# Optimization experiments

Hardware: AMD Instinct MI355X
Metric: run time of the kernel (lower is better)

The kernel has to match this reference:

```python
"""Hybrid diffusion / flow-matching backbone layer over latent tokens with an un-noised context prefix.

Inputs:
  x      (BATCH, SEQ, D_MODEL)      noisy latent tokens, flattened grid (row = t // GRID_W, col = t % GRID_W)
  c      (BATCH, D_MODEL)           timestep + pooled-condition vector (adaLN source for latent tokens)
  ctx    (BATCH, CTX_LEN, D_MODEL)  context tokens (plain sequence, no grid)
  c_ctx  (D_MODEL,)                 learned constant modulation vector for context tokens
  per-layer weights stacked along a leading DEPTH axis.
Output: latent stream (BATCH, SEQ, D_MODEL).

Per layer (post-norm with DeepNorm residual scaling, adaLN shift/scale/gate on every sub-layer):
  1. half-step SwiGLU FFN (residual weight 1/2)
  2. token mixing: one combined input projection feeding two parallel branches on the same input,
     A = bidirectional chunkwise mLSTM (8 heads, exponential input gate, sigmoid forget gate,
         running-max stabiliser, separate gates per direction, directions summed),
     B = Conformer convolution module (GLU -> width-31 depthwise conv along grid rows / columns ->
         LayerNorm -> swish -> pointwise projection),
     each projected to D_MODEL, merged by per-channel sigmoid gates, one output projection
  3. half-step SwiGLU FFN (residual weight 1/2)
Context tokens use the same weights, read only context; latent mLSTM scans start from the final
context states of their own direction.
"""
import jax
import jax.numpy as jnp
from jax import lax

D_MODEL = 2048
BATCH = 2
SEQ = 4096
DEPTH = 1

CTX_LEN = 256
GRID_W = 64
N_HEADS = 8
DH_QK = D_MODEL // 16
DH_V = D_MODEL // 8
D_QK = N_HEADS * DH_QK
D_V = N_HEADS * DH_V
D_CONV = D_MODEL // 2
CONV_W = 31
CONV_PAD = CONV_W // 2
D_FF = 256 * ((8 * D_MODEL // 3 + 255) // 256)
CHUNK = 128
N_GATE = 4 * N_HEADS
OFF_K = 0
OFF_V = OFF_K + D_QK
OFF_GATE = OFF_V + D_V
N_STATE_COLS = OFF_GATE + N_GATE
OFF_Q = N_STATE_COLS
OFF_O = OFF_Q + D_QK
OFF_GLU = OFF_O + D_V
OFF_MERGE = OFF_GLU + 2 * D_CONV
N_IN = OFF_MERGE + 2 * D_MODEL
DEEPNORM_ALPHA = (2.0 * DEPTH) ** 0.25
DEEPNORM_BETA = (8.0 * DEPTH) ** -0.25
FFN_RES_WEIGHT = 0.5
LN_EPS = 1e-5
M_INIT = -1e4


def layer_norm(x, g, b=None):
    xf = x.astype(jnp.float32)
    mu = jnp.mean(xf, axis=-1, keepdims=True)
    var = jnp.mean(jnp.square(xf - mu), axis=-1, keepdims=True)
    y = (xf - mu) * lax.rsqrt(var + LN_EPS) * g
    if b is not None:
        y = y + b
    return y.astype(x.dtype)


def swiglu(h, w13, w2):
    a, g = jnp.split(h @ w13, 2, axis=-1)
    return (jax.nn.silu(a) * g) @ w2


def to_heads(p, dh):
    bsz, t, _ = p.shape
    return p.reshape(bsz, t, N_HEADS, dh).transpose(0, 2, 1, 3)


def flip_t(a):
    return jnp.flip(a, axis=2)


def zero_state(bsz):
    return (jnp.zeros((bsz, N_HEADS, DH_QK, DH_V), jnp.float32),
            jnp.zeros((bsz, N_HEADS, DH_QK), jnp.float32),
            jnp.full((bsz, N_HEADS), M_INIT, jnp.float32))


def mlstm_states(k, v, li, lf, state0):
    '''Chunk-level recurrence of the stabilised mLSTM state.
    k [B,H,T,dk], v [B,H,T,dv], li (log input gate) / lf (log forget gate) [B,H,T] float32.
    state0 = (C [B,H,dk,dv], n [B,H,dk], m [B,H]).
    Returns states at the start of every chunk ([B,H,NC,...]) and the final state.'''
    bsz, nh, t, dk = k.shape
    nc = t // CHUNK
    kc = k.reshape(bsz, nh, nc, CHUNK, dk)
    vc = v.reshape(bsz, nh, nc, CHUNK, v.shape[-1])
    lic = li.reshape(bsz, nh, nc, CHUNK)
    b = jnp.cumsum(lf.reshape(bsz, nh, nc, CHUNK), axis=-1)
    g = b[..., -1]
    a = g[..., None] - b + lic
    m_loc = jnp.max(a, axis=-1)
    kw = kc * jnp.exp(a - m_loc[..., None])[..., None]
    c_in = jnp.einsum('bhcld,bhcle->bhcde', kw, vc)
    n_in = jnp.sum(kw, axis=-2)

    def step(carry, inp):
        cm, nv, m = carry
        c_i, n_i, g_i, ml_i = inp
        m_new = jnp.maximum(g_i + m, ml_i)
        s_old = jnp.exp(g_i + m - m_new)
        s_in = jnp.exp(ml_i - m_new)
        c_new = s_old[..., None, None] * cm + s_in[..., None, None] * c_i
        n_new = s_old[..., None] * nv + s_in[..., None] * n_i
        return (c_new, n_new, m_new), (cm, nv, m)

    xs = (jnp.moveaxis(c_in, 2, 0), jnp.moveaxis(n_in, 2, 0),
          jnp.moveaxis(g, 2, 0), jnp.moveaxis(m_loc, 2, 0))
    final, starts = lax.scan(step, state0, xs)
    starts = (jnp.moveaxis(starts[0], 0, 2), jnp.moveaxis(starts[1], 0, 2), jnp.moveaxis(starts[2], 0, 2))
    return starts, final


def mlstm_outputs(q, k, v, li, lf, starts):
    '''h_t = (C_t q_t) / max(|n_t . q_t|, exp(-m_t)) in chunkwise-parallel form.
    q [B,H,T,dk] (pre-scaled), starts = per-chunk start states. Returns [B,H,T,dv] float32.'''
    c0, n0, m0 = starts
    bsz, nh, t, dk = q.shape
    nc = t // CHUNK
    qc = q.reshape(bsz, nh, nc, CHUNK, dk)
    kc = k.reshape(bsz, nh, nc, CHUNK, dk)
    vc = v.reshape(bsz, nh, nc, CHUNK, v.shape[-1])
    lic = li.reshape(bsz, nh, nc, CHUNK)
    b = jnp.cumsum(lf.reshape(bsz, nh, nc, CHUNK), axis=-1)
    lower = jnp.tril(jnp.ones((CHUNK, CHUNK), dtype=bool))
    d = jnp.where(lower, b[..., :, None] - b[..., None, :] + lic[..., None, :], -jnp.inf)
    m_inter = b + m0[..., None]
    m_j = jnp.maximum(m_inter, jnp.max(d, axis=-1))
    w_intra = jnp.exp(d - m_j[..., None])
    w_inter = jnp.exp(m_inter - m_j)
    s = jnp.einsum('bhcjd,bhcsd->bhcjs', qc, kc) * w_intra
    num = (jnp.einsum('bhcjs,bhcse->bhcje', s, vc)
           + w_inter[..., None] * jnp.einsum('bhcjd,bhcde->bhcje', qc, c0))
    den = jnp.sum(s, axis=-1) + w_inter * jnp.einsum('bhcjd,bhcd->bhcj', qc, n0)
    h = num / jnp.maximum(jnp.abs(den), jnp.exp(-m_j))[..., None]
    return h.reshape(bsz, nh, t, -1)


def mlstm_direction(q, k, v, li, lf, state0):
    starts, _ = mlstm_states(k, v, li, lf, state0)
    return mlstm_outputs(q, k, v, li, lf, starts)


def state_inputs(p):
    k = to_heads(p[..., OFF_K:OFF_V], DH_QK)
    v = to_heads(p[..., OFF_V:OFF_GATE], DH_V)
    gates = p[..., OFF_GATE:N_STATE_COLS].astype(jnp.float32)
    bsz, t, _ = gates.shape
    gates = gates.reshape(bsz, t, 4, N_HEADS).transpose(2, 0, 3, 1)
    fwd = (gates[0], jax.nn.log_sigmoid(gates[1]))
    bwd = (gates[2], jax.nn.log_sigmoid(gates[3]))
    return k, v, fwd, bwd


def depthwise_conv(u, w, pad_h, pad_w):
    return lax.conv_general_dilated(u, w.astype(u.dtype), (1, 1), (pad_h, pad_w),
                                    dimension_numbers=('NHWC', 'HWIO', 'NHWC'),
                                    feature_group_count=u.shape[-1])


def depthwise_conv_grid(u, w):
    bsz, t, ch = u.shape
    rows = t // GRID_W
    half = ch // 2
    grid = u.reshape(bsz, rows, GRID_W, ch)
    yh = depthwise_conv(grid[..., :half], w[:, :half].reshape(1, CONV_W, 1, half), (0, 0), (CONV_PAD, CONV_PAD))
    yv = depthwise_conv(grid[..., half:], w[:, half:].reshape(CONV_W, 1, 1, ch - half), (CONV_PAD, CONV_PAD), (0, 0))
    return jnp.concatenate([yh, yv], axis=-1).reshape(bsz, t, ch)


def depthwise_conv_tokens(u, w):
    ch = u.shape[-1]
    y = depthwise_conv(u[:, None], w.reshape(1, CONV_W, 1, ch), (0, 0), (CONV_PAD, CONV_PAD))
    return y[:, 0]


def hybrid_layer(x, ctx, c, c_ctx, w_ada, b_ada, w_in, b_in, mh_ln_g, conv_w, conv_b,
                 conv_ln_g, conv_ln_b, w_m_out, w_c_out, w_o, ffn1_w13, ffn1_w2,
                 ffn2_w13, ffn2_w2, post_ln_g, post_ln_b, ctx_out):
    bsz = x.shape[0]
    mod_x = (jax.nn.silu(c) @ w_ada + b_ada).reshape(bsz, 3, 3, D_MODEL)
    mod_c = (jax.nn.silu(c_ctx) @ w_ada + b_ada).reshape(1, 3, 3, D_MODEL)

    def mod_in(h, sub, mod):
        return h * (1.0 + mod[:, sub, 1][:, None]) + mod[:, sub, 0][:, None]

    def residual(h, sub, out, mod, weight):
        gate = mod[:, sub, 2][:, None]
        return layer_norm(DEEPNORM_ALPHA * h + weight * gate * out, post_ln_g[sub], post_ln_b[sub])

    def mlstm_finish(h, o):
        t = h.shape[2]
        h = layer_norm(h.transpose(0, 2, 1, 3), mh_ln_g.reshape(N_HEADS, DH_V))
        h = h.reshape(h.shape[0], t, D_V).astype(o.dtype) * jax.nn.sigmoid(o)
        return h @ w_m_out

    def conv_module(glu, grid):
        a, g = jnp.split(glu, 2, axis=-1)
        u = a * jax.nn.sigmoid(g)
        y = depthwise_conv_grid(u, conv_w) if grid else depthwise_conv_tokens(u, conv_w)
        y = layer_norm(y + conv_b, conv_ln_g, conv_ln_b)
        return jax.nn.silu(y) @ w_c_out

    def merge(p, y_m, y_c):
        g_m, g_c = jnp.split(p[..., OFF_MERGE:], 2, axis=-1)
        return (jax.nn.sigmoid(g_m) * y_m + jax.nn.sigmoid(g_c) * y_c) @ w_o

    x = residual(x, 0, swiglu(mod_in(x, 0, mod_x), ffn1_w13, ffn1_w2), mod_x, FFN_RES_WEIGHT)
    ctx = residual(ctx, 0, swiglu(mod_in(ctx, 0, mod_c), ffn1_w13, ffn1_w2), mod_c, FFN_RES_WEIGHT)

    hx = mod_in(x, 1, mod_x)
    hc = mod_in(ctx, 1, mod_c)
    px = hx @ w_in + b_in
    if ctx_out:
        pc = hc @ w_in + b_in
    else:
        pc = hc @ w_in[:, :N_STATE_COLS] + b_in[:N_STATE_COLS]

    kc, vc, (li_cf, lf_cf), (li_cb, lf_cb) = state_inputs(pc)
    zero = zero_state(bsz)
    st_cf, fin_cf = mlstm_states(kc, vc, li_cf, lf_cf, zero)
    st_cb, fin_cb = mlstm_states(flip_t(kc), flip_t(vc), flip_t(li_cb), flip_t(lf_cb), zero)

    kx, vx, (li_xf, lf_xf), (li_xb, lf_xb) = state_inputs(px)
    qx = to_heads(px[..., OFF_Q:OFF_O], DH_QK) * (DH_QK ** -0.5)
    h_x = (mlstm_direction(qx, kx, vx, li_xf, lf_xf, fin_cf)
           + flip_t(mlstm_direction(flip_t(qx), flip_t(kx), flip_t(vx), flip_t(li_xb), flip_t(lf_xb), fin_cb)))
    y_m = mlstm_finish(h_x, px[..., OFF_O:OFF_GLU])
    y_c = conv_module(px[..., OFF_GLU:OFF_MERGE], True)
    x = residual(x, 1, merge(px, y_m, y_c), mod_x, 1.0)

    if ctx_out:
        qc = to_heads(pc[..., OFF_Q:OFF_O], DH_QK) * (DH_QK ** -0.5)
        h_c = (mlstm_outputs(qc, kc, vc, li_cf, lf_cf, st_cf)
               + flip_t(mlstm_outputs(flip_t(qc), flip_t(kc), flip_t(vc), flip_t(li_cb), flip_t(lf_cb), st_cb)))
        yc_m = mlstm_finish(h_c, pc[..., OFF_O:OFF_GLU])
        yc_c = conv_module(pc[..., OFF_GLU:OFF_MERGE], False)
        ctx = residual(ctx, 1, merge(pc, yc_m, yc_c), mod_c, 1.0)

    x = residual(x, 2, swiglu(mod_in(x, 2, mod_x), ffn2_w13, ffn2_w2), mod_x, FFN_RES_WEIGHT)
    if ctx_out:
        ctx = residual(ctx, 2, swiglu(mod_in(ctx, 2, mod_c), ffn2_w13, ffn2_w2), mod_c, FFN_RES_WEIGHT)
        return x, ctx
    return x, None


def setup_inputs(seed: int = 0) -> dict:
    key = jax.random.key(seed)
    ks = jax.random.split(key, 24)

    def nrm(k, shape, scale):
        return jax.random.normal(k, shape, jnp.float32) * scale

    beta = DEEPNORM_BETA
    x = nrm(ks[0], (BATCH, SEQ, D_MODEL), 1.0)
    c = nrm(ks[1], (BATCH, D_MODEL), 1.0)
    ctx = nrm(ks[2], (BATCH, CTX_LEN, D_MODEL), 1.0)
    c_ctx = nrm(ks[3], (D_MODEL,), 1.0)
    w_ada = nrm(ks[4], (DEPTH, D_MODEL, 9 * D_MODEL), D_MODEL ** -0.5)
    b_ada = nrm(ks[5], (DEPTH, 9 * D_MODEL), 0.02)
    col_scale = jnp.concatenate([jnp.ones((OFF_V,), jnp.float32),
                                 jnp.full((D_V,), beta, jnp.float32),
                                 jnp.ones((N_IN - OFF_GATE,), jnp.float32)])
    w_in = nrm(ks[6], (DEPTH, D_MODEL, N_IN), D_MODEL ** -0.5) * col_scale
    f_bias = jnp.linspace(3.0, 6.0, N_HEADS, dtype=jnp.float32)
    gate_bias = jnp.concatenate([jnp.zeros((N_HEADS,), jnp.float32), f_bias,
                                 jnp.zeros((N_HEADS,), jnp.float32), f_bias])
    b_in = nrm(ks[7], (DEPTH, N_IN), 0.02).at[:, OFF_GATE:N_STATE_COLS].add(gate_bias)
    mh_ln_g = 1.0 + nrm(ks[8], (DEPTH, D_V), 0.02)
    conv_w = nrm(ks[9], (DEPTH, CONV_W, D_CONV), CONV_W ** -0.5)
    conv_b = nrm(ks[10], (DEPTH, D_CONV), 0.02)
    conv_ln_g = 1.0 + nrm(ks[11], (DEPTH, D_CONV), 0.02)
    conv_ln_b = nrm(ks[12], (DEPTH, D_CONV), 0.02)
    w_m_out = nrm(ks[13], (DEPTH, D_V, D_MODEL), D_V ** -0.5 * beta)
    w_c_out = nrm(ks[14], (DEPTH, D_CONV, D_MODEL), D_CONV ** -0.5 * beta)
    w_o = nrm(ks[15], (DEPTH, D_MODEL, D_MODEL), D_MODEL ** -0.5 * beta)
    ffn1_w13 = nrm(ks[16], (DEPTH, D_MODEL, 2 * D_FF), D_MODEL ** -0.5 * beta)
    ffn1_w2 = nrm(ks[17], (DEPTH, D_FF, D_MODEL), D_FF ** -0.5 * beta)
    ffn2_w13 = nrm(ks[18], (DEPTH, D_MODEL, 2 * D_FF), D_MODEL ** -0.5 * beta)
    ffn2_w2 = nrm(ks[19], (DEPTH, D_FF, D_MODEL), D_FF ** -0.5 * beta)
    post_ln_g = 1.0 + nrm(ks[20], (DEPTH, 3, D_MODEL), 0.02)
    post_ln_b = nrm(ks[21], (DEPTH, 3, D_MODEL), 0.02)
    return {'x': x, 'c': c, 'ctx': ctx, 'c_ctx': c_ctx, 'w_ada': w_ada, 'b_ada': b_ada,
            'w_in': w_in, 'b_in': b_in, 'mh_ln_g': mh_ln_g, 'conv_w': conv_w, 'conv_b': conv_b,
            'conv_ln_g': conv_ln_g, 'conv_ln_b': conv_ln_b, 'w_m_out': w_m_out, 'w_c_out': w_c_out,
            'w_o': w_o, 'ffn1_w13': ffn1_w13, 'ffn1_w2': ffn1_w2, 'ffn2_w13': ffn2_w13,
            'ffn2_w2': ffn2_w2, 'post_ln_g': post_ln_g, 'post_ln_b': post_ln_b}


def reference(x, c, ctx, c_ctx, w_ada, b_ada, w_in, b_in, mh_ln_g, conv_w, conv_b, conv_ln_g,
              conv_ln_b, w_m_out, w_c_out, w_o, ffn1_w13, ffn1_w2, ffn2_w13, ffn2_w2,
              post_ln_g, post_ln_b):
    for l in range(DEPTH):
        x, ctx = hybrid_layer(x, ctx, c, c_ctx, w_ada[l], b_ada[l], w_in[l], b_in[l], mh_ln_g[l],
                              conv_w[l], conv_b[l], conv_ln_g[l], conv_ln_b[l], w_m_out[l],
                              w_c_out[l], w_o[l], ffn1_w13[l], ffn1_w2[l], ffn2_w13[l], ffn2_w2[l],
                              post_ln_g[l], post_ln_b[l], l < DEPTH - 1)
    return x
```

## Files before the change

kernel.hip:

```cpp
#include <hip/hip_runtime.h>
#include <hip/hip_cooperative_groups.h>
#include <cstdio>
#include <cstdint>
namespace cg = cooperative_groups;
namespace pg8 {
#define PG8_LAS __attribute__((address_space(3)))
typedef unsigned short bf16_t;
typedef short bf16x8 __attribute__((ext_vector_type(8)));
typedef float f32x4 __attribute__((ext_vector_type(4)));
typedef unsigned u32x4 __attribute__((ext_vector_type(4)));
constexpr int BM = 256, BK = 64, HALF = 128, HTB = HALF * BK * 2  , STAGE_BYTES = 8 * HTB, NXCD = 8, WGM = 8;

__host__ __device__ __forceinline__ int lds_byte(int r, int c) { const int st = (r >> 4) * 2 + (c >> 5), rr = r & 15, cc = c & 31, ob = rr * 64 + cc * 2; return st * 1024 + (ob ^ (((ob >> 9) & 1) << 5)); }
__host__ __device__ __forceinline__ void stage_rc(int b, int& R, int& C) { const int st = b / 1024, sb = b % 1024, swz = sb ^ (((sb >> 9) & 1) << 5); R = (st >> 1) * 16 + swz / 64; C = (st & 1) * 32 + (swz % 64) / 2; }
__host__ __device__ __forceinline__ int perm32(int rho) { const int n = rho >> 4, i = rho & 15; return 8 * (i >> 2) + 4 * n + (i & 3); }

struct Unit { int pm, pn, kp; };
struct Gemm { const bf16_t* A; const bf16_t* Bt; int M, N, K, ld; };

struct StaticOrder {
    int nM, nN, nwg, G, c;
    __host__ __device__ void init(int M, int N, int G_, int c_) { nM = M / BM; nN = N / BM; nwg = nM * nN; G = G_; c = c_; }
    __host__ __device__ bool next(int i, Unit& u) const {
        const long L = (long)i * G + c; if (L >= nwg) return false;
        int wgid = (int)L; { const int q = nwg / NXCD, r = nwg % NXCD, xcd = wgid % NXCD, off = wgid / NXCD; wgid = (xcd < r ? xcd * (q + 1) : r * (q + 1) + (xcd - r) * q) + off; }
        const int nig = WGM * nN, gid = wgid / nig, fm = gid * WGM, gsz = (nM - fm) < WGM ? (nM - fm) : WGM;
        u.pm = fm + ((wgid % nig) % gsz); u.pn = (wgid % nig) / gsz; u.kp = 0; return true;
    }
    __device__ __forceinline__ void a_ready(const Unit&) const {}
    __device__ __forceinline__ void done(const Unit&) const {}
};
__device__ __forceinline__ unsigned cvt_pk_bf16(float lo, float hi) { unsigned r; asm volatile("v_cvt_pk_bf16_f32 %0, %1, %2" : "=v"(r) : "v"(lo), "v"(hi)); return r; }
typedef float f32x2 __attribute__((ext_vector_type(2)));
template <class Epi, class Sched, bool ALIGN_EPI = false, bool SP2 = false>
__device__ __forceinline__ void gemm_phase(PG8_LAS unsigned char* lds, const Gemm g, const Sched& S, const Epi& E) {
    const int tid = threadIdx.x, wid = __builtin_amdgcn_readfirstlane(tid >> 6), lane = tid & 63, wr = wid >> 2, wc = wid & 3, fr = lane & 15, fq = lane >> 4;
    const int K = g.K, nt = K / BK;
    unsigned voffA[2], voffB[2];
#pragma unroll
    for (int i = 0; i < 2; ++i) { int R, C; stage_rc(tid * 16 + i * 8192, R, C); const int Rb = Epi::PERM ? ((R & ~31) + perm32(R & 31)) : R;
        voffA[i] = (unsigned)(R * g.ld + C) * 2u; voffB[i] = (unsigned)(Rb * g.ld + C) * 2u; }
    const size_t kstep = (size_t)(BK * 2);
    const size_t hstep = (size_t)HALF * g.ld * 2;
    const size_t tstep = 2 * hstep;
    const unsigned ldsw = (unsigned)wid * 1024u;
    const int aoff = lds_byte(wr * 64 + fr, fq * 8), boff = lds_byte(wc * 32 + fr, fq * 8);
#define PG8_SA(b, h) (((b) * 2 + (h)) * HTB)
#define PG8_SB(b, h) ((4 + (b) * 2 + (h)) * HTB)
#define PG8_STAGE(bufoff, gbase, voff) do { _Pragma("unroll") for (int _i = 0; _i < 2; ++_i) \
        __builtin_amdgcn_global_load_lds((const unsigned*)((const char*)(gbase) + (voff)[_i]), (PG8_LAS unsigned*)(lds + (bufoff) + ldsw + _i * 8192), 16, 0, 0); } while (0)
#define PG8_LDA(dst, b, h) do { _Pragma("unroll") for (int m = 0; m < 4; ++m) _Pragma("unroll") for (int k = 0; k < 2; ++k) dst[m][k] = *(const PG8_LAS bf16x8*)(lds + PG8_SA(b, h) + aoff + m * 2048 + k * 1024); } while (0)
#define PG8_LDB(dst, b, h) do { _Pragma("unroll") for (int n = 0; n < 2; ++n) _Pragma("unroll") for (int k = 0; k < 2; ++k) dst[n][k] = *(const PG8_LAS bf16x8*)(lds + PG8_SB(b, h) + boff + n * 2048 + k * 1024); } while (0)
#define PG8_MMA(ai, bj, At, Bt) do { __builtin_amdgcn_s_setprio(1); _Pragma("unroll") for (int m = 0; m < 4; ++m) _Pragma("unroll") for (int n = 0; n < 2; ++n) _Pragma("unroll") for (int k = 0; k < 2; ++k) \
        acc[ai][bj][m][n] = __builtin_amdgcn_mfma_f32_16x16x32_bf16(Bt[n][k], At[m][k], acc[ai][bj][m][n], 0, 0, 0); __builtin_amdgcn_s_setprio(0); } while (0)
#define PG8_WAIT_V(n) asm volatile("s_waitcnt vmcnt(" #n ")" ::: "memory")
#define PG8_WAIT_L(n) asm volatile("s_waitcnt lgkmcnt(" #n ")" ::: "memory")
#define PG8_BAR __builtin_amdgcn_s_barrier()
#define PG8_SCHED __builtin_amdgcn_sched_barrier(0)
    Unit cur, nxt; int ui = 0;
    if (!S.next(0, cur)) return;
    f32x4 acc[2][2][4][2];
#pragma unroll
    for (int a = 0; a < 2; ++a)
#pragma unroll
        for (int b = 0; b < 2; ++b)
#pragma unroll
            for (int m = 0; m < 4; ++m)
#pragma unroll
                for (int n = 0; n < 2; ++n) acc[a][b][m][n] = (f32x4){0.f, 0.f, 0.f, 0.f};
    bf16x8 At[4][2], B0[2][2], B1[2][2];
    const char* cA = (const char*)g.A + (size_t)cur.pm * tstep + (size_t)cur.kp * K * 2; const char* cB = (const char*)g.Bt + (size_t)cur.pn * tstep + (size_t)cur.kp * K * 2;
    S.a_ready(cur);
    if constexpr (SP2) {
        PG8_STAGE(PG8_SB(0, 0), cB, voffB); PG8_STAGE(PG8_SB(0, 1), cB + hstep, voffB); PG8_STAGE(PG8_SA(0, 0), cA, voffA); PG8_STAGE(PG8_SA(0, 1), cA + hstep, voffA);
        if (wr == 1) PG8_BAR;
        PG8_WAIT_V(2); PG8_BAR;
        PG8_STAGE(PG8_SB(1, 0), cB + kstep, voffB); PG8_STAGE(PG8_SA(1, 0), cA + kstep, voffA); PG8_STAGE(PG8_SB(1, 1), cB + hstep + kstep, voffB);
        PG8_WAIT_V(6); PG8_BAR;
    } else {
        PG8_STAGE(PG8_SB(0, 0), cB, voffB); PG8_STAGE(PG8_SA(0, 0), cA, voffA); PG8_STAGE(PG8_SB(0, 1), cB + hstep, voffB); PG8_STAGE(PG8_SA(0, 1), cA + hstep, voffA);
        if (wr == 1) PG8_BAR;
        PG8_WAIT_V(4); PG8_BAR;
        PG8_STAGE(PG8_SB(1, 0), cB + kstep, voffB); PG8_STAGE(PG8_SA(1, 0), cA + kstep, voffA); PG8_STAGE(PG8_SB(1, 1), cB + hstep + kstep, voffB);
        PG8_WAIT_V(6); PG8_BAR;
    }
    for (;;) {
        const bool has_next = S.next(ui + 1, nxt);
        const char* nA = has_next ? (const char*)g.A + (size_t)nxt.pm * tstep + (size_t)nxt.kp * K * 2 : cA; const char* nB = has_next ? (const char*)g.Bt + (size_t)nxt.pn * tstep + (size_t)nxt.kp * K * 2 : cB;
        for (int t = 0; t < nt; t += 2) {
            const bool last = (t == nt - 2);
            const char* a1 = cA + (size_t)(t + 1) * kstep;
            const char* a2 = last ? nA : cA + (size_t)(t + 2) * kstep; const char* b2 = last ? nB : cB + (size_t)(t + 2) * kstep;
            const char* a3 = a2 + kstep; const char* b3 = b2 + kstep;
            if (last && has_next) S.a_ready(nxt);
            if constexpr (SP2) {
            PG8_LDB(B0, 0, 0); PG8_LDB(B1, 0, 1); PG8_SCHED; PG8_LDA(At, 0, 0); PG8_STAGE(PG8_SA(1, 1), a1 + hstep, voffA);
            PG8_WAIT_V(8); PG8_WAIT_L(0); PG8_BAR; PG8_MMA(0, 0, At, B0); PG8_MMA(0, 1, At, B1); PG8_BAR; PG8_SCHED;
            PG8_LDA(At, 0, 1); PG8_STAGE(PG8_SB(0, 0), b2, voffB); PG8_STAGE(PG8_SB(0, 1), b2 + hstep, voffB); PG8_STAGE(PG8_SA(0, 0), a2, voffA);
            PG8_WAIT_V(8); PG8_WAIT_L(0); PG8_BAR; PG8_MMA(1, 0, At, B0); PG8_MMA(1, 1, At, B1); PG8_BAR; PG8_SCHED;
            PG8_LDB(B0, 1, 0); PG8_LDB(B1, 1, 1); PG8_SCHED; PG8_LDA(At, 1, 0); PG8_STAGE(PG8_SA(0, 1), a2 + hstep, voffA);
            PG8_WAIT_V(8); PG8_WAIT_L(0); PG8_BAR; PG8_MMA(0, 0, At, B0); PG8_MMA(0, 1, At, B1); PG8_BAR; PG8_SCHED;
            PG8_LDA(At, 1, 1); PG8_STAGE(PG8_SB(1, 0), b3, voffB); PG8_STAGE(PG8_SB(1, 1), b3 + hstep, voffB); PG8_STAGE(PG8_SA(1, 0), a3, voffA);
            PG8_WAIT_V(8); PG8_WAIT_L(0); PG8_BAR; PG8_MMA(1, 0, At, B0); PG8_MMA(1, 1, At, B1); PG8_BAR; PG8_SCHED;
            } else {
            PG8_LDB(B0, 0, 0); PG8_SCHED; PG8_LDA(At, 0, 0); PG8_STAGE(PG8_SA(1, 1), a1 + hstep, voffA);
            PG8_WAIT_L(8); PG8_BAR; PG8_WAIT_L(0); PG8_MMA(0, 0, At, B0); PG8_BAR; PG8_SCHED;
            PG8_LDB(B1, 0, 1); PG8_STAGE(PG8_SB(0, 0), b2, voffB);
            PG8_BAR; PG8_WAIT_L(0); PG8_MMA(0, 1, At, B1); PG8_BAR;
            PG8_LDA(At, 0, 1); PG8_STAGE(PG8_SA(0, 0), a2, voffA);
            PG8_BAR; PG8_WAIT_L(0); PG8_MMA(1, 0, At, B0); PG8_BAR; PG8_SCHED;
            PG8_STAGE(PG8_SB(0, 1), b2 + hstep, voffB);
            PG8_WAIT_V(6); PG8_BAR; PG8_MMA(1, 1, At, B1); PG8_BAR;
            PG8_LDB(B0, 1, 0); PG8_SCHED; PG8_LDA(At, 1, 0); PG8_STAGE(PG8_SA(0, 1), a2 + hstep, voffA);
            PG8_WAIT_L(8); PG8_BAR; PG8_WAIT_L(0); PG8_MMA(0, 0, At, B0); PG8_BAR; PG8_SCHED;
            PG8_LDB(B1, 1, 1); PG8_STAGE(PG8_SB(1, 0), b3, voffB);
            PG8_BAR; PG8_WAIT_L(0); PG8_MMA(0, 1, At, B1); PG8_BAR;
            PG8_LDA(At, 1, 1); PG8_STAGE(PG8_SA(1, 0), a3, voffA);
            PG8_BAR; PG8_WAIT_L(0); PG8_MMA(1, 0, At, B0); PG8_BAR; PG8_SCHED;
            PG8_STAGE(PG8_SB(1, 1), b3 + hstep, voffB);
            PG8_WAIT_V(6); PG8_BAR; PG8_MMA(1, 1, At, B1); PG8_BAR;
            }
        }
        if constexpr (ALIGN_EPI) { if (wr == 0) PG8_BAR; }
        if constexpr (!Epi::AFTER_DRAIN) { E(acc, cur, wr, wc, fr, fq); S.done(cur); }
        if (!has_next) break;
#pragma unroll
        for (int a = 0; a < 2; ++a)
#pragma unroll
            for (int b = 0; b < 2; ++b)
#pragma unroll
                for (int m = 0; m < 4; ++m)
#pragma unroll
                    for (int n = 0; n < 2; ++n) acc[a][b][m][n] = (f32x4){0.f, 0.f, 0.f, 0.f};
        cur = nxt; cA = nA; cB = nB; ++ui;
        if constexpr (ALIGN_EPI) { if (wr == 1) PG8_BAR; }
    }
    PG8_WAIT_V(0);
    if constexpr (!ALIGN_EPI) { if (wr == 0) PG8_BAR; }
    PG8_BAR;
    if constexpr (Epi::AFTER_DRAIN) { E.fused(acc, cur, wr, wc, fr, fq, lds, wid, lane); S.done(cur); }
#undef PG8_SA
#undef PG8_SB
#undef PG8_STAGE
#undef PG8_LDA
#undef PG8_LDB
#undef PG8_MMA
#undef PG8_WAIT_V
#undef PG8_WAIT_L
#undef PG8_BAR
#undef PG8_SCHED
}
}

using pg8::f32x4; using pg8::bf16x8; using pg8::u32x4; using pg8::bf16_t;
#define LAS __attribute__((address_space(3)))
typedef unsigned u32x2 __attribute__((ext_vector_type(2)));
typedef float f32x2v __attribute__((ext_vector_type(2)));

constexpr int D = 2048, SEQ = 4096, MX = 8192, MC = 512, MT = 8704, CTXL = 256;
constexpr int NH = 8, DQK = 1024, DV = 2048, DCONV = 1024, DFF = 5632;
constexpr int NINP = 12544;
constexpr float LN_EPS = 1e-5f, ALPHA = 1.189207115002721f  , QSCALE = 0.08838834764831845f;
constexpr int NWAVES = 8, NTHREADS = 512;

constexpr size_t MiB = 1u << 20;
constexpr size_t WS_MOD = 4096, WS_BAR = 256 * 1024, WS_BPERM = 512 * 1024;
constexpr size_t WS_W13A = 1 * MiB, WS_W2A = 45 * MiB, WS_WIN = 67 * MiB, WS_WM = 116 * MiB, WS_WC = 124 * MiB, WS_WO = 128 * MiB, WS_W13B = 136 * MiB, WS_W2B = 180 * MiB;
constexpr size_t WS_ACTA = 202 * MiB, WS_HBUF = 236 * MiB, WS_OBUF = 330 * MiB;
constexpr size_t WS_KB = 402 * MiB, WS_VB = 419 * MiB, WS_QB = 453 * MiB, WS_OB = 469 * MiB, WS_UB = 501 * MiB, WS_GM = 517 * MiB, WS_GC = 549 * MiB, WS_GATES = 581 * MiB, WS_AC = 583 * MiB;
constexpr size_t WS_END = 599 * MiB;

constexpr int LDS_BYTES = 135168;

__device__ __forceinline__ float bf2f(unsigned b) { return __uint_as_float(b << 16); }
__device__ __forceinline__ float bflo(unsigned w) { return __uint_as_float(w << 16); }
__device__ __forceinline__ float bfhi(unsigned w) { return __uint_as_float(w & 0xffff0000u); }
__device__ __forceinline__ unsigned pk2(float lo, float hi) { return pg8::cvt_pk_bf16(lo, hi); }
__device__ __forceinline__ float sigm(float x) { return __builtin_amdgcn_rcpf(1.f + __expf(-x)); }
__device__ __forceinline__ float wsum(float v) {
#pragma unroll
    for (int o = 32; o >= 1; o >>= 1) v += __shfl_xor(v, o);
    return v;
}

struct Frame {
    const float *x, *c, *ctx, *c_ctx, *w_ada, *b_ada, *w_in, *b_in, *mh_g, *conv_w, *conv_b, *conv_g, *conv_bb, *w_m, *w_c, *w_o, *f1w13, *f1w2, *f2w13, *f2w2, *pg, *pb;
    float* out; unsigned char* ws;
    float *mod, *bperm, *OBUF, *GATES;
    bf16_t *W13A, *W2A, *WIN, *WM, *WC, *WO, *W13B, *W2B, *ACTA, *HBUF, *KB, *VB, *QB, *OB, *UB, *GM, *GC, *AC;
};

struct EpiSwiGLU {
    static constexpr bool PERM = true, AFTER_DRAIN = false;
    bf16_t* H;
    __device__ __forceinline__ void operator()(const f32x4 (&acc)[2][2][4][2], const pg8::Unit& u, int wr, int wc, int fr, int fq) const {
        const int row0 = u.pm * 256 + wr * 64 + fr, col0 = u.pn * 128 + wc * 32 + 8 * fq;
#pragma unroll
        for (int ai = 0; ai < 2; ++ai)
#pragma unroll
            for (int m = 0; m < 4; ++m) {
                bf16_t* p = H + (size_t)(row0 + ai * 128 + m * 16) * DFF + col0;
                float h[8];
#pragma unroll
                for (int n = 0; n < 2; ++n)
#pragma unroll
                    for (int j = 0; j < 4; ++j) { const float a = acc[ai][0][m][n][j], g = acc[ai][1][m][n][j]; h[n * 4 + j] = a * sigm(a) * g; }
                u32x4 w; w.x = pk2(h[0], h[1]); w.y = pk2(h[2], h[3]); w.z = pk2(h[4], h[5]); w.w = pk2(h[6], h[7]);
                *(u32x4*)p = w;
            }
    }
};
struct EpiF32 {
    static constexpr bool PERM = false, AFTER_DRAIN = false;
    float* C;
    __device__ __forceinline__ void operator()(const f32x4 (&acc)[2][2][4][2], const pg8::Unit& u, int wr, int wc, int fr, int fq) const {
        const int row0 = u.pm * 256 + wr * 64 + fr, col0 = u.pn * 256 + wc * 32 + 4 * fq;
#pragma unroll
        for (int ai = 0; ai < 2; ++ai)
#pragma unroll
            for (int m = 0; m < 4; ++m) { float* rowp = C + (size_t)(row0 + ai * 128 + m * 16) * D + col0;
#pragma unroll
                for (int bj = 0; bj < 2; ++bj)
#pragma unroll
                    for (int n = 0; n < 2; ++n) *(f32x4*)(rowp + bj * 128 + n * 16) = acc[ai][bj][m][n]; }
    }
};
struct EpiGateT {
    static constexpr bool PERM = false, AFTER_DRAIN = false;
    float* T; const bf16_t* G;
    __device__ __forceinline__ void operator()(const f32x4 (&acc)[2][2][4][2], const pg8::Unit& u, int wr, int wc, int fr, int fq) const {
        const int row0 = u.pm * 256 + wr * 64 + fr, col0 = u.pn * 256 + wc * 32 + 4 * fq;
#pragma unroll
        for (int ai = 0; ai < 2; ++ai)
#pragma unroll
            for (int m = 0; m < 4; ++m) { const size_t ro = (size_t)(row0 + ai * 128 + m * 16) * D + col0;
#pragma unroll
                for (int bj = 0; bj < 2; ++bj)
#pragma unroll
                    for (int n = 0; n < 2; ++n) { const size_t o = ro + bj * 128 + n * 16; const u32x2 gv = *(const u32x2*)(G + o); const f32x4 a = acc[ai][bj][m][n];
                        f32x4 r; r[0] = a[0] * bflo(gv.x); r[1] = a[1] * bfhi(gv.x); r[2] = a[2] * bflo(gv.y); r[3] = a[3] * bfhi(gv.y); *(f32x4*)(T + o) = r; } }
    }
};
struct EpiMerge {
    static constexpr bool PERM = false, AFTER_DRAIN = false;
    const float* T; const bf16_t* G; bf16_t* O;
    __device__ __forceinline__ void operator()(const f32x4 (&acc)[2][2][4][2], const pg8::Unit& u, int wr, int wc, int fr, int fq) const {
        const int row0 = u.pm * 256 + wr * 64 + fr, col0 = u.pn * 256 + wc * 32 + 4 * fq;
#pragma unroll
        for (int ai = 0; ai < 2; ++ai)
#pragma unroll
            for (int m = 0; m < 4; ++m) { const size_t ro = (size_t)(row0 + ai * 128 + m * 16) * D + col0;
#pragma unroll
                for (int bj = 0; bj < 2; ++bj)
#pragma unroll
                    for (int n = 0; n < 2; ++n) { const size_t o = ro + bj * 128 + n * 16; const u32x2 gv = *(const u32x2*)(G + o); const f32x4 t = *(const f32x4*)(T + o); const f32x4 a = acc[ai][bj][m][n];
                        u32x2 w; w.x = pk2(a[0] * bflo(gv.x) + t[0], a[1] * bfhi(gv.x) + t[1]); w.y = pk2(a[2] * bflo(gv.y) + t[2], a[3] * bfhi(gv.y) + t[3]); *(u32x2*)(O + o) = w; } }
    }
};
struct EpiInProj {
    static constexpr bool PERM = true, AFTER_DRAIN = false;
    const float* bias; bf16_t *KB, *VB, *QB, *OB, *UB, *GM, *GC; float* GATES;
    __device__ __forceinline__ void operator()(const f32x4 (&acc)[2][2][4][2], const pg8::Unit& u, int wr, int wc, int fr, int fq) const {
        const int pn = u.pn, row0 = u.pm * 256 + wr * 64 + fr, lc0 = wc * 32 + 8 * fq;
        if (pn == 48) {
            if (wc == 0) {
                const f32x4 b0 = *(const f32x4*)(bias + 12288 + 8 * fq), b1 = *(const f32x4*)(bias + 12288 + 8 * fq + 4);
#pragma unroll
                for (int ai = 0; ai < 2; ++ai)
#pragma unroll
                    for (int m = 0; m < 4; ++m) { float* p = GATES + (size_t)(row0 + ai * 128 + m * 16) * 32 + 8 * fq;
                        *(f32x4*)p = acc[ai][0][m][0] + b0; *(f32x4*)(p + 4) = acc[ai][0][m][1] + b1; }
            }
            return;
        }
        if (pn >= 24 && pn < 32) {
            const int col = (pn - 24) * 128 + lc0;
            const f32x4 ba0 = *(const f32x4*)(bias + pn * 256 + lc0), ba1 = *(const f32x4*)(bias + pn * 256 + lc0 + 4);
            const f32x4 bg0 = *(const f32x4*)(bias + pn * 256 + 128 + lc0), bg1 = *(const f32x4*)(bias + pn * 256 + 128 + lc0 + 4);
#pragma unroll
            for (int ai = 0; ai < 2; ++ai)
#pragma unroll
                for (int m = 0; m < 4; ++m) {
                    const f32x4 a0 = acc[ai][0][m][0] + ba0, a1 = acc[ai][0][m][1] + ba1, g0 = acc[ai][1][m][0] + bg0, g1 = acc[ai][1][m][1] + bg1;
                    u32x4 w; w.x = pk2(a0[0] * sigm(g0[0]), a0[1] * sigm(g0[1])); w.y = pk2(a0[2] * sigm(g0[2]), a0[3] * sigm(g0[3]));
                    w.z = pk2(a1[0] * sigm(g1[0]), a1[1] * sigm(g1[1])); w.w = pk2(a1[2] * sigm(g1[2]), a1[3] * sigm(g1[3]));
                    *(u32x4*)(UB + (size_t)(row0 + ai * 128 + m * 16) * DCONV + col) = w;
                }
            return;
        }
        bf16_t* dst; int ldc, cb, mode;
        if (pn < 4) { dst = KB; ldc = DQK; cb = pn * 256; mode = 0; }
        else if (pn < 12) { dst = VB; ldc = DV; cb = (pn - 4) * 256; mode = 0; }
        else if (pn < 16) { dst = QB; ldc = DQK; cb = (pn - 12) * 256; mode = 1; }
        else if (pn < 24) { dst = OB; ldc = DV; cb = (pn - 16) * 256; mode = 2; }
        else if (pn < 40) { dst = GM; ldc = D; cb = (pn - 32) * 256; mode = 2; }
        else { dst = GC; ldc = D; cb = (pn - 40) * 256; mode = 2; }
#pragma unroll
        for (int bj = 0; bj < 2; ++bj) {
            const f32x4 b0 = *(const f32x4*)(bias + pn * 256 + bj * 128 + lc0), b1 = *(const f32x4*)(bias + pn * 256 + bj * 128 + lc0 + 4);
#pragma unroll
            for (int ai = 0; ai < 2; ++ai)
#pragma unroll
                for (int m = 0; m < 4; ++m) {
                    f32x4 v0 = acc[ai][bj][m][0] + b0, v1 = acc[ai][bj][m][1] + b1;
                    if (mode == 1) { v0 = v0 * QSCALE; v1 = v1 * QSCALE; }
                    if (mode == 2) {
#pragma unroll
                        for (int j = 0; j < 4; ++j) { v0[j] = sigm(v0[j]); v1[j] = sigm(v1[j]); } }
                    u32x4 w; w.x = pk2(v0[0], v0[1]); w.y = pk2(v0[2], v0[3]); w.z = pk2(v1[0], v1[1]); w.w = pk2(v1[2], v1[3]);
                    *(u32x4*)(dst + (size_t)(row0 + ai * 128 + m * 16) * ldc + cb + bj * 128 + lc0) = w;
                }
        }
    }
};
struct InProjOrder {
    pg8::StaticOrder so;
    __device__ void init(int G, int c) { so.init(MX, NINP, G, c); }
    __device__ bool next(int i, pg8::Unit& u) const {
        if (so.next(i, u)) return true;
        const long L = (long)i * so.G + so.c - so.nwg; if (L >= 26) return false;
        const int j = (int)L % 13; u.pm = 32 + (int)L / 13; u.pn = j < 12 ? j : 48; u.kp = 0; return true;
    }
    __device__ __forceinline__ void a_ready(const pg8::Unit&) const {}
    __device__ __forceinline__ void done(const pg8::Unit&) const {}
};

constexpr int CTX_KSPLIT = 11;
struct CtxSplitOrder {
    int G, c;
    __device__ bool next(int i, pg8::Unit& u) const {
        const long L = (long)i * G + c; if (L >= 16 * CTX_KSPLIT) return false;
        const int t = (int)L / CTX_KSPLIT; u.kp = (int)L % CTX_KSPLIT; u.pm = 32 + (t >> 3); u.pn = t & 7; return true;
    }
    __device__ __forceinline__ void a_ready(const pg8::Unit&) const {}
    __device__ __forceinline__ void done(const pg8::Unit&) const {}
};
struct EpiPart {
    static constexpr bool PERM = false, AFTER_DRAIN = false;
    float* P;
    __device__ __forceinline__ void operator()(const f32x4 (&acc)[2][2][4][2], const pg8::Unit& u, int wr, int wc, int fr, int fq) const {
        const int row0 = (u.pm - 32) * 256 + wr * 64 + fr, col0 = u.pn * 256 + wc * 32 + 4 * fq;
        float* base = P + (size_t)u.kp * MC * D;
#pragma unroll
        for (int ai = 0; ai < 2; ++ai)
#pragma unroll
            for (int m = 0; m < 4; ++m) { float* rowp = base + (size_t)(row0 + ai * 128 + m * 16) * D + col0;
#pragma unroll
                for (int bj = 0; bj < 2; ++bj)
#pragma unroll
                    for (int n = 0; n < 2; ++n) *(f32x4*)(rowp + bj * 128 + n * 16) = acc[ai][bj][m][n]; }
    }
};

__device__ __forceinline__ int map_col(int mode, int n) {
    if (mode == 0) return n;
    if (mode == 1) { const int t = n >> 8, i = n & 255; return i < 128 ? 128 * t + i : DFF + 128 * t + (i - 128); }
    if (n < 3072) return n;
    if (n < 4096) return 3104 + (n - 3072);
    if (n < 6144) return 4128 + (n - 4096);
    if (n < 8192) { const int t = (n - 6144) >> 8, i = (n - 6144) & 255; return i < 128 ? 6176 + 128 * t + i : 6176 + 1024 + 128 * t + (i - 128); }
    if (n < 12288) return 8224 + (n - 8192);
    if (n < 12320) return 3072 + (n - 12288);
    return -1;
}
__device__ __forceinline__ void adaln_group(const Frame& F, int grp, LAS unsigned char* lds) {
    LAS float* sc = (LAS float*)lds;
    LAS float* red = (LAS float*)(lds + 3 * 2048 * 4);
    const int tid = threadIdx.x;
    for (int i = tid; i < 3 * 2048; i += NTHREADS) { const int r = i >> 11, k = i & 2047; const float v = r < 2 ? F.c[r * 2048 + k] : F.c_ctx[k]; sc[i] = v * (1.f / (1.f + expf(-v))); }
    __syncthreads();
    const int c4 = tid % 18, kg = tid / 18, n0 = grp * 72 + c4 * 4;
    f32x4 a0 = {0.f, 0.f, 0.f, 0.f}, a1 = a0, a2 = a0;
    if (kg < 28) {
        const float* wp = F.w_ada + n0;
        int k = kg;
        for (; k + 28 * 7 < 2048; k += 28 * 8) {
            f32x4 wv[8];
#pragma unroll
            for (int u = 0; u < 8; ++u) wv[u] = __builtin_nontemporal_load((const f32x4*)(wp + (size_t)(k + 28 * u) * (9 * D)));
#pragma unroll
            for (int u = 0; u < 8; ++u) { const int kk = k + 28 * u; a0 += wv[u] * sc[kk]; a1 += wv[u] * sc[2048 + kk]; a2 += wv[u] * sc[4096 + kk]; }
        }
        for (; k < 2048; k += 28) { const f32x4 w = __builtin_nontemporal_load((const f32x4*)(wp + (size_t)k * (9 * D))); a0 += w * sc[k]; a1 += w * sc[2048 + k]; a2 += w * sc[4096 + k]; }
        LAS float* p = red + (kg * 18 + c4) * 12;
        *(LAS f32x4*)p = a0; *(LAS f32x4*)(p + 4) = a1; *(LAS f32x4*)(p + 8) = a2;
    }
    __syncthreads();
    if (tid < 216) {
        const int cc = tid / 12, e = tid % 12, r = e >> 2, j = e & 3; float s = 0.f;
        for (int g = 0; g < 28; ++g) s += red[(g * 18 + cc) * 12 + e];
        const int n = grp * 72 + cc * 4 + j;
        F.mod[r * (9 * D) + n] = s + F.b_ada[n];
    }
    __syncthreads();
}
__device__ __forceinline__ void cvt_tile(const float* W, int Nsrc, bf16_t* Bt, int K, int k0, int n0, int mode) {
    const int tid = threadIdx.x, n4 = tid & 63, kgrp = tid >> 6;
    const int n = n0 + 4 * n4, src = map_col(mode, n), kb = k0 + 8 * kgrp;
    f32x4 v[8];
    if (src >= 0) {
#pragma unroll
        for (int i = 0; i < 8; ++i) v[i] = __builtin_nontemporal_load((const f32x4*)(W + (size_t)(kb + i) * Nsrc + src));
    } else {
#pragma unroll
        for (int i = 0; i < 8; ++i) v[i] = (f32x4){0.f, 0.f, 0.f, 0.f};
    }
#pragma unroll
    for (int c = 0; c < 4; ++c) { u32x4 w; w.x = pk2(v[0][c], v[1][c]); w.y = pk2(v[2][c], v[3][c]); w.z = pk2(v[4][c], v[5][c]); w.w = pk2(v[6][c], v[7][c]);
        *(u32x4*)(Bt + (size_t)(n + c) * K + kb) = w; }
}
__device__ __forceinline__ void p0_prep(const Frame& F, LAS unsigned char* lds) {
    for (int g = blockIdx.x; g < 256; g += gridDim.x) adaln_group(F, g, lds);
    for (int i = blockIdx.x * NTHREADS + threadIdx.x; i < NINP; i += gridDim.x * NTHREADS) { const int s = map_col(2, i); F.bperm[i] = s >= 0 ? F.b_in[s] : 0.f; }
    constexpr int T0 = 1408, T1 = 704, T2 = 1568, T3 = 256, T4 = 128, T5 = 256, T6 = 1408, T7 = 704, TT = T0 + T1 + T2 + T3 + T4 + T5 + T6 + T7;
    for (int T = blockIdx.x; T < TT; T += gridDim.x) {
        int t = T; const float* W; bf16_t* Bt; int Nsrc, K, Np, mode;
        if (t < T0) { W = F.f1w13; Bt = F.W13A; Nsrc = 2 * DFF; K = D; Np = 2 * DFF; mode = 1; }
        else if ((t -= T0) < T1) { W = F.f1w2; Bt = F.W2A; Nsrc = D; K = DFF; Np = D; mode = 0; }
        else if ((t -= T1) < T2) { W = F.w_in; Bt = F.WIN; Nsrc = 12320; K = D; Np = NINP; mode = 2; }
        else if ((t -= T2) < T3) { W = F.w_m; Bt = F.WM; Nsrc = D; K = DV; Np = D; mode = 0; }
        else if ((t -= T3) < T4) { W = F.w_c; Bt = F.WC; Nsrc = D; K = DCONV; Np = D; mode = 0; }
        else if ((t -= T4) < T5) { W = F.w_o; Bt = F.WO; Nsrc = D; K = D; Np = D; mode = 0; }
        else if ((t -= T5) < T6) { W = F.f2w13; Bt = F.W13B; Nsrc = 2 * DFF; K = D; Np = 2 * DFF; mode = 1; }
        else { t -= T6; W = F.f2w2; Bt = F.W2B; Nsrc = D; K = DFF; Np = D; mode = 0; }
        const int ntn = Np / 256, tn = t % ntn, tk = t / ntn;
        cvt_tile(W, Nsrc, Bt, K, tk * 64, tn * 256, mode);
    }
}

__device__ __forceinline__ void store_modin(const f32x4 (&y)[8], const float* modr, int sub, bf16_t* arow, int lane) {
    const float* shift = modr + (sub * 3 + 0) * D; const float* scale = modr + (sub * 3 + 1) * D;
#pragma unroll
    for (int i = 0; i < 8; ++i) { const int idx = (i * 64 + lane) * 4; const f32x4 s = *(const f32x4*)(scale + idx), sh = *(const f32x4*)(shift + idx);
        const f32x4 o = y[i] * (s + 1.f) + sh; u32x2 w; w.x = pk2(o[0], o[1]); w.y = pk2(o[2], o[3]); *(u32x2*)(arow + idx) = w; }
}
__device__ __forceinline__ void p_modin0(const Frame& F) {
    const int lane = threadIdx.x & 63, wv = threadIdx.x >> 6;
    for (int row = blockIdx.x * NWAVES + wv; row < MT; row += gridDim.x * NWAVES) {
        const float* src = row < MX ? F.x + (size_t)row * D : F.ctx + (size_t)(row - MX) * D;
        const int r = row < MX ? row >> 12 : 2;
        f32x4 y[8];
#pragma unroll
        for (int i = 0; i < 8; ++i) y[i] = *(const f32x4*)(src + (i * 64 + lane) * 4);
        store_modin(y, F.mod + r * 9 * D, 0, F.ACTA + (size_t)row * D, lane);
    }
}
template <int SUB> __device__ __forceinline__ void p_residual(const Frame& F, float weight, int nrows, const float* PART) {
    const int lane = threadIdx.x & 63, wv = threadIdx.x >> 6;
    for (int row = blockIdx.x * NWAVES + wv; row < nrows; row += gridDim.x * NWAVES) {
        const bool isx = row < MX;
        const float* xin = isx ? ((SUB == 0 ? F.x : (const float*)F.out) + (size_t)row * D) : F.ctx + (size_t)(row - MX) * D;
        const int r = isx ? row >> 12 : 2;
        const float* modr = F.mod + r * 9 * D; const float* gate = modr + (SUB * 3 + 2) * D;
        const float* orow = F.OBUF + (size_t)row * D; const float* lg = F.pg + SUB * D; const float* lb = F.pb + SUB * D;
        f32x4 v[8]; float s = 0.f;
#pragma unroll
        for (int i = 0; i < 8; ++i) { const int idx = (i * 64 + lane) * 4; const f32x4 xv = *(const f32x4*)(xin + idx), gv = *(const f32x4*)(gate + idx); f32x4 ov;
            if (isx) ov = *(const f32x4*)(orow + idx);
            else { ov = (f32x4){0.f, 0.f, 0.f, 0.f};
#pragma unroll
                for (int p = 0; p < CTX_KSPLIT; ++p) ov += *(const f32x4*)(PART + ((size_t)p * MC + (row - MX)) * D + idx); }
            v[i] = xv * ALPHA + (gv * weight) * ov; s += (v[i][0] + v[i][1]) + (v[i][2] + v[i][3]); }
        const float mean = wsum(s) * (1.f / D); float q = 0.f;
#pragma unroll
        for (int i = 0; i < 8; ++i) { v[i] = v[i] - mean; q += (v[i][0] * v[i][0] + v[i][1] * v[i][1]) + (v[i][2] * v[i][2] + v[i][3] * v[i][3]); }
        const float rstd = rsqrtf(wsum(q) * (1.f / D) + LN_EPS);
#pragma unroll
        for (int i = 0; i < 8; ++i) { const int idx = (i * 64 + lane) * 4; v[i] = v[i] * rstd * *(const f32x4*)(lg + idx) + *(const f32x4*)(lb + idx);
            if (isx) *(f32x4*)(F.out + (size_t)row * D + idx) = v[i]; }
        if (SUB < 2) store_modin(v, modr, SUB + 1, F.ACTA + (size_t)row * D, lane);
    }
}
__device__ __forceinline__ void p_headnorm(const Frame& F, const float* HF0, const float* HF1) {
    const int lane = threadIdx.x & 63, wv = threadIdx.x >> 6;
    for (int row = blockIdx.x * NWAVES + wv; row < MX; row += gridDim.x * NWAVES) {
#pragma unroll
        for (int hh = 0; hh < NH; ++hh) {
            const size_t o = (size_t)row * DV + hh * 256 + lane * 4;
            f32x4 v = *(const f32x4*)(HF0 + o) + *(const f32x4*)(HF1 + o);
            const float mean = wsum((v[0] + v[1]) + (v[2] + v[3])) * (1.f / 256.f);
            v = v - mean;
            const float rstd = rsqrtf(wsum((v[0] * v[0] + v[1] * v[1]) + (v[2] * v[2] + v[3] * v[3])) * (1.f / 256.f) + LN_EPS);
            const f32x4 g = *(const f32x4*)(F.mh_g + hh * 256 + lane * 4); const u32x2 so = *(const u32x2*)(F.OB + o);
            v = v * rstd * g;
            u32x2 w; w.x = pk2(v[0] * bflo(so.x), v[1] * bfhi(so.x)); w.y = pk2(v[2] * bflo(so.y), v[3] * bfhi(so.y));
            *(u32x2*)(F.ACTA + o) = w;
        }
    }
}

constexpr int LP = 136;
constexpr int L_Q = 0, L_K = 34816, L_KT = 69632, L_VT = 104448, L_CT = 117504, L_ARR = 130560;
__device__ __forceinline__ float logsig(float x) { return fminf(x, 0.f) - log1pf(expf(-fabsf(x))); }
__device__ __forceinline__ int chunk_row0(int cc, int dir, int b) { if (cc < 2) { const int ci = dir ? 1 - cc : cc; return MX + b * CTXL + ci * 128; } const int xi = dir ? 33 - cc : cc - 2; return b * SEQ + xi * 128; }
__device__ __forceinline__ unsigned short hsel(const u32x4& v, int i) { const unsigned w = (i >> 1) == 0 ? v.x : (i >> 1) == 1 ? v.y : (i >> 1) == 2 ? v.z : v.w; return (unsigned short)((i & 1) ? (w >> 16) : (w & 0xffffu)); }

__device__ __forceinline__ void mlstm_unit(const Frame& F, int unit, LAS unsigned char* lds, float* HF0, float* HF1) {
    const int tid = threadIdx.x, lane = tid & 63, w = __builtin_amdgcn_readfirstlane(tid >> 6), l15 = lane & 15, q = lane >> 4;
    const int dir = unit >> 7, b = (unit >> 6) & 1, h = (unit >> 3) & 7, sl = unit & 7;
    LAS bf16_t* sQ = (LAS bf16_t*)(lds + L_Q); LAS bf16_t* sK = (LAS bf16_t*)(lds + L_K); LAS bf16_t* sKt = (LAS bf16_t*)(lds + L_KT);
    LAS bf16_t* sVt = (LAS bf16_t*)(lds + L_VT); LAS bf16_t* sCt = (LAS bf16_t*)(lds + L_CT);
    LAS float* sU = (LAS float*)(lds + L_ARR); LAS float* sM = sU + 128; LAS float* sB = sU + 256; LAS float* sW = sU + 384; LAS float* sS = sU + 512;
    float* HF = dir ? HF1 : HF0;
    for (int i = tid; i < 16 * LP; i += NTHREADS) sVt[32 * LP + i] = (i < LP) ? (bf16_t)0x3F80 : (bf16_t)0;
    for (int i = tid; i < 48 * LP; i += NTHREADS) sCt[i] = 0;
    f32x4 accC[3];
#pragma unroll
    for (int nt = 0; nt < 3; ++nt) accC[nt] = (f32x4){0.f, 0.f, 0.f, 0.f};
    float m_run = -1e4f;
    const int rg = tid >> 4, cgp = tid & 15;
    u32x4 kreg[4], qreg[4]; unsigned vreg[4]; float gi[2], gf[2];
    const int kcol = h * 128 + 8 * cgp, vcol = h * 256 + sl * 32 + 2 * cgp, gcol = dir * 16 + h;
#pragma unroll
    for (int r = 0; r < 4; ++r) qreg[r] = (u32x4){0u, 0u, 0u, 0u};
    gi[0] = gi[1] = gf[0] = gf[1] = 0.f;
#define ML_LOAD(cc) do { const int _r0 = chunk_row0((cc), dir, b); \
        _Pragma("unroll") for (int r = 0; r < 4; ++r) { const int j = 4 * rg + r; const size_t row = (size_t)(_r0 + (dir ? 127 - j : j)); \
            kreg[r] = *(const u32x4*)(F.KB + row * DQK + kcol); if ((cc) >= 2) qreg[r] = *(const u32x4*)(F.QB + row * DQK + kcol); vreg[r] = *(const unsigned*)(F.VB + row * DV + vcol); } \
        if (w == 0) { _Pragma("unroll") for (int e = 0; e < 2; ++e) { const int j = 2 * lane + e; const size_t row = (size_t)(_r0 + (dir ? 127 - j : j)); gi[e] = F.GATES[row * 32 + gcol]; gf[e] = F.GATES[row * 32 + gcol + 8]; } } } while (0)
    ML_LOAD(0);
    for (int cc = 0; cc < 34; ++cc) {
        const bool isx = cc >= 2;
        const int row0 = chunk_row0(cc, dir, b);
#pragma unroll
        for (int r = 0; r < 4; ++r) { *(LAS u32x4*)(sK + (4 * rg + r) * LP + 8 * cgp) = kreg[r]; if (isx) *(LAS u32x4*)(sQ + (4 * rg + r) * LP + 8 * cgp) = qreg[r]; }
#pragma unroll
        for (int i = 0; i < 8; ++i) { const int d = 8 * cgp + i; u32x2 wv; wv.x = (unsigned)hsel(kreg[0], i) | ((unsigned)hsel(kreg[1], i) << 16); wv.y = (unsigned)hsel(kreg[2], i) | ((unsigned)hsel(kreg[3], i) << 16);
            *(LAS u32x2*)(sKt + d * LP + 8 * ((rg >> 1) ^ (cgp & 7)) + 4 * (rg & 1)) = wv; }
#pragma unroll
        for (int i = 0; i < 2; ++i) { const int e = 2 * cgp + i; u32x2 wv;
            wv.x = (i ? (vreg[0] >> 16) : (vreg[0] & 0xffffu)) | ((i ? (vreg[1] >> 16) : (vreg[1] & 0xffffu)) << 16);
            wv.y = (i ? (vreg[2] >> 16) : (vreg[2] & 0xffffu)) | ((i ? (vreg[3] >> 16) : (vreg[3] & 0xffffu)) << 16);
            *(LAS u32x2*)(sVt + e * LP + 4 * rg) = wv; }
        if (w == 0) {
            const float lf0 = logsig(gf[0]), lf1 = logsig(gf[1]), p = lf0 + lf1; float incl = p;
#pragma unroll
            for (int o = 1; o < 64; o <<= 1) { const float t = __shfl_up(incl, o); if (lane >= o) incl += t; }
            const float b0 = incl - p + lf0, b1 = incl, u0 = gi[0] - b0, u1 = gi[1] - b1;
            float im = fmaxf(u0, u1);
#pragma unroll
            for (int o = 1; o < 64; o <<= 1) { const float t = __shfl_up(im, o); if (lane >= o) im = fmaxf(im, t); }
            float ex = __shfl_up(im, 1); if (lane == 0) ex = -INFINITY;
            const float pm0 = fmaxf(ex, u0), pm1 = fmaxf(pm0, u1);
            const float g = __shfl(b1, 63), pml = __shfl(pm1, 63);
            const float Ml = fmaxf(m_run, pml);
            sU[2 * lane] = u0; sU[2 * lane + 1] = u1; sM[2 * lane] = fmaxf(m_run, pm0); sM[2 * lane + 1] = fmaxf(m_run, pm1);
            sB[2 * lane] = b0; sB[2 * lane + 1] = b1; sW[2 * lane] = expf(u0 - Ml); sW[2 * lane + 1] = expf(u1 - Ml);
            if (lane == 0) { sS[0] = expf(m_run - Ml); sS[1] = m_run; }
            m_run = g + Ml;
        }
        if (cc + 1 < 34) ML_LOAD(cc + 1);
        __syncthreads();
        if (isx) {
            bf16x8 qf[4];
#pragma unroll
            for (int ks = 0; ks < 4; ++ks) qf[ks] = *(const LAS bf16x8*)(sQ + (16 * w + l15) * LP + 32 * ks + 8 * q);
            f32x4 accO[3];
#pragma unroll
            for (int nt = 0; nt < 3; ++nt) accO[nt] = (f32x4){0.f, 0.f, 0.f, 0.f};
#pragma unroll
            for (int ks = 0; ks < 4; ++ks)
#pragma unroll
                for (int nt = 0; nt < 3; ++nt) { const bf16x8 bfr = *(const LAS bf16x8*)(sCt + (16 * nt + l15) * LP + 32 * ks + 8 * q); accO[nt] = __builtin_amdgcn_mfma_f32_16x16x32_bf16(qf[ks], bfr, accO[nt], 0, 0, 0); }
            const float m_old = sS[1];
#pragma unroll
            for (int i = 0; i < 4; ++i) { const float wi = __expf(m_old - sM[16 * w + 4 * q + i]);
#pragma unroll
                for (int nt = 0; nt < 3; ++nt) accO[nt][i] *= wi; }
            const float Mj = sM[16 * w + l15];
            for (int mt = 0; mt <= w; ++mt) {
                f32x4 s = (f32x4){0.f, 0.f, 0.f, 0.f};
#pragma unroll
                for (int ks = 0; ks < 4; ++ks) { const bf16x8 a = *(const LAS bf16x8*)(sK + (16 * mt + l15) * LP + 32 * ks + 8 * q); s = __builtin_amdgcn_mfma_f32_16x16x32_bf16(a, qf[ks], s, 0, 0, 0); }
                const f32x4 uu = *(const LAS f32x4*)(sU + 16 * mt + 4 * q);
                float pv[4];
#pragma unroll
                for (int i = 0; i < 4; ++i) { const float e = s[i] * __expf(uu[i] - Mj); pv[i] = (mt == w && (4 * q + i) > l15) ? 0.f : e; }
                u32x2 wv; wv.x = pk2(pv[0], pv[1]); wv.y = pk2(pv[2], pv[3]);
                *(LAS u32x2*)(sQ + (16 * w + l15) * LP + 16 * mt + 4 * q) = wv;
            }
            if (!(w & 1)) { u32x2 z; z.x = 0u; z.y = 0u; *(LAS u32x2*)(sQ + (16 * w + l15) * LP + 16 * (w + 1) + 4 * q) = z; }
            const int nks = (w >> 1) + 1;
            for (int ks = 0; ks < nks; ++ks) {
                const bf16x8 a = *(const LAS bf16x8*)(sQ + (16 * w + l15) * LP + 32 * ks + 8 * q);
#pragma unroll
                for (int nt = 0; nt < 3; ++nt) { const bf16x8 bfr = *(const LAS bf16x8*)(sVt + (16 * nt + l15) * LP + 32 * ks + 8 * q); accO[nt] = __builtin_amdgcn_mfma_f32_16x16x32_bf16(a, bfr, accO[nt], 0, 0, 0); }
            }
#pragma unroll
            for (int i = 0; i < 4; ++i) {
                const int j = 16 * w + 4 * q + i;
                const float den = __shfl(accO[2][i], lane & 48);
                const float dd = fmaxf(fabsf(den), __expf(-(sB[j] + sM[j]))), inv = 1.f / dd;
                float* hp = HF + (size_t)(row0 + (dir ? 127 - j : j)) * DV + h * 256 + sl * 32 + l15;
                hp[0] = accO[0][i] * inv; hp[16] = accO[1][i] * inv;
            }
        }
        {
            const float decay = sS[0];
#pragma unroll
            for (int nt = 0; nt < 3; ++nt) accC[nt] = accC[nt] * decay;
            const int d = 16 * w + l15;
#pragma unroll
            for (int ks = 0; ks < 4; ++ks) {
                const u32x4 kv = *(const LAS u32x4*)(sKt + d * LP + 8 * ((4 * ks + q) ^ ((d >> 3) & 7)));
                const f32x4 w0 = *(const LAS f32x4*)(sW + 32 * ks + 8 * q), w1 = *(const LAS f32x4*)(sW + 32 * ks + 8 * q + 4);
                u32x4 av; av.x = pk2(bflo(kv.x) * w0[0], bfhi(kv.x) * w0[1]); av.y = pk2(bflo(kv.y) * w0[2], bfhi(kv.y) * w0[3]);
                av.z = pk2(bflo(kv.z) * w1[0], bfhi(kv.z) * w1[1]); av.w = pk2(bflo(kv.w) * w1[2], bfhi(kv.w) * w1[3]);
                const bf16x8 a = __builtin_bit_cast(bf16x8, av);
#pragma unroll
                for (int nt = 0; nt < 3; ++nt) { const bf16x8 bfr = *(const LAS bf16x8*)(sVt + (16 * nt + l15) * LP + 32 * ks + 8 * q); accC[nt] = __builtin_amdgcn_mfma_f32_16x16x32_bf16(a, bfr, accC[nt], 0, 0, 0); }
            }
        }
        __syncthreads();
#pragma unroll
        for (int nt = 0; nt < 3; ++nt) { u32x2 wv; wv.x = pk2(accC[nt][0], accC[nt][1]); wv.y = pk2(accC[nt][2], accC[nt][3]); *(LAS u32x2*)(sCt + (16 * nt + l15) * LP + 16 * w + 4 * q) = wv; }
    }
#undef ML_LOAD
    __syncthreads();
}

__device__ __forceinline__ void conv_unit(const Frame& F, int unit, LAS unsigned char* lds) {
    const int tid = threadIdx.x, lane = tid & 63, wv = tid >> 6, c0 = 2 * tid;
    const int b = unit >> 7, r = (unit >> 1) & 63, half = unit & 1;
    const bf16_t* U = F.UB + (size_t)(b * SEQ) * DCONV + c0;
    float y0[32], y1[32];
#pragma unroll
    for (int j = 0; j < 32; ++j) { y0[j] = 0.f; y1[j] = 0.f; }
    if (tid < 256) {
        float w0[31], w1[31];
#pragma unroll
        for (int k = 0; k < 31; ++k) { const f32x2v ww = *(const f32x2v*)(F.conv_w + k * DCONV + c0); w0[k] = ww.x; w1[k] = ww.y; }
#pragma unroll
        for (int i = 0; i < 62; ++i) {
            const int col = half * 32 - 15 + i; float u0 = 0.f, u1 = 0.f;
            if (col >= 0 && col < 64) { const unsigned v = *(const unsigned*)(U + (size_t)(r * 64 + col) * DCONV); u0 = bflo(v); u1 = bfhi(v); }
#pragma unroll
            for (int j = 0; j < 32; ++j) { const int k = i - j; if (k >= 0 && k <= 30) { y0[j] += w0[k] * u0; y1[j] += w1[k] * u1; } }
        }
    } else {
        for (int k = 0; k < 31; ++k) {
            const int rr = r + k - 15; if (rr < 0 || rr >= 64) continue;
            const f32x2v ww = *(const f32x2v*)(F.conv_w + k * DCONV + c0);
            const bf16_t* up = U + (size_t)(rr * 64 + half * 32) * DCONV;
#pragma unroll
            for (int j = 0; j < 32; ++j) { const unsigned v = *(const unsigned*)(up + (size_t)j * DCONV); y0[j] += ww.x * bflo(v); y1[j] += ww.y * bfhi(v); }
        }
    }
    const f32x2v cb = *(const f32x2v*)(F.conv_b + c0);
    LAS float* red = (LAS float*)lds;
    LAS float* stat = red + 512;
#pragma unroll
    for (int j = 0; j < 32; ++j) {
        y0[j] += cb.x; y1[j] += cb.y;
        const float s1 = wsum(y0[j] + y1[j]), s2 = wsum(y0[j] * y0[j] + y1[j] * y1[j]);
        if (lane == 0) { red[wv * 64 + j] = s1; red[wv * 64 + 32 + j] = s2; }
    }
    __syncthreads();
    if (tid < 32) { float a = 0.f, q = 0.f;
#pragma unroll
        for (int g = 0; g < 8; ++g) { a += red[g * 64 + tid]; q += red[g * 64 + 32 + tid]; }
        const float mean = a * (1.f / DCONV), var = fmaxf(q * (1.f / DCONV) - mean * mean, 0.f);
        stat[2 * tid] = mean; stat[2 * tid + 1] = rsqrtf(var + LN_EPS); }
    __syncthreads();
    const f32x2v lg = *(const f32x2v*)(F.conv_g + c0), lb = *(const f32x2v*)(F.conv_bb + c0);
    bf16_t* ap = F.AC + (size_t)(b * SEQ + r * 64 + half * 32) * DCONV + c0;
#pragma unroll
    for (int j = 0; j < 32; ++j) {
        const float mean = stat[2 * j], rstd = stat[2 * j + 1];
        const float a0 = (y0[j] - mean) * rstd * lg.x + lb.x, a1 = (y1[j] - mean) * rstd * lg.y + lb.y;
        *(unsigned*)(ap + (size_t)j * DCONV) = pk2(a0 * sigm(a0), a1 * sigm(a1));
    }
    __syncthreads();
}

typedef unsigned v4u_unused __attribute__((ext_vector_type(4)));
#define XB_TMO      128
#define XB_XCNT(j)  (256  + 64 * (j))
#define XB_XSUB(j)  (1280 + 64 * (j))
#define XB_XGEN(j)  (2304 + 64 * (j))
#define XB_TOP      3328
#define XB_TOPGEN   3392
#define XCD_BAR_WORDS 3456
#define XB_SPIN_CAP (1u << 18)

__device__ __forceinline__ unsigned xb_ld(unsigned* p)              { return __hip_atomic_load(p, __ATOMIC_RELAXED, __HIP_MEMORY_SCOPE_AGENT); }
__device__ __forceinline__ unsigned xb_add(unsigned* p, unsigned v) { return __hip_atomic_fetch_add(p, v, __ATOMIC_RELAXED, __HIP_MEMORY_SCOPE_AGENT); }
__device__ __forceinline__ unsigned xb_xcc_id() { return (unsigned)__builtin_amdgcn_s_getreg((3 << 11) | 20) & 0xFu; }
#define XB_SPIN(cond, bar) do { unsigned _sp = 0; while (cond) { __builtin_amdgcn_s_sleep(1); \
    if ((++_sp & 255u) == 0u) { if (xb_ld(&(bar)[XB_TMO])) break; if (_sp > XB_SPIN_CAP) { atomicAdd(&(bar)[XB_TMO], 1u); break; } } } } while (0)

struct XcdBarrier {
    unsigned* bar; unsigned x;
    volatile LAS unsigned* st;
};

__device__ __forceinline__ XcdBarrier xcd_barrier_post(unsigned* bar, volatile LAS unsigned* st) {
    XcdBarrier b; b.bar = bar; b.x = xb_xcc_id(); b.st = st;
    if (threadIdx.x == 0) (void)xb_add(&bar[XB_XCNT(b.x)], 1u);
    return b;
}
__device__ __forceinline__ void xcd_barrier_complete(unsigned* bar, unsigned x, unsigned& nloc, unsigned& nx) {
    const unsigned G = gridDim.x * gridDim.y * gridDim.z;
    unsigned sum, cnt, mine, sp = 0u;
    for (;;) {
        sum = 0u; cnt = 0u; mine = 0u;
#pragma unroll
        for (unsigned j = 0; j < 16; ++j) { const unsigned c = xb_ld(&bar[XB_XCNT(j)]); sum += c; cnt += (c > 0u) ? 1u : 0u; mine = (j == x) ? c : mine; }
        if (sum == G) break;
        __builtin_amdgcn_s_sleep(1);
        if ((++sp & 255u) == 0u) { if (xb_ld(&bar[XB_TMO])) break; if (sp > XB_SPIN_CAP) { atomicAdd(&bar[XB_TMO], 1u); break; } }
    }
    nloc = mine > 0u ? mine : 1u; nx = cnt > 0u ? cnt : 1u;
}

__device__ __forceinline__ void xcd_barrier(const XcdBarrier& b) {
    asm volatile("s_waitcnt vmcnt(0)" ::: "memory");
    __syncthreads();
    if (threadIdx.x == 0) {
        unsigned* bar = b.bar;
        __builtin_amdgcn_s_waitcnt(0);
        unsigned nloc = b.st[0], nx = b.st[1];
        if (nloc == 0u) { xcd_barrier_complete(bar, b.x, nloc, nx); b.st[0] = nloc; b.st[1] = nx; }
        const unsigned old = xb_add(&bar[XB_XSUB(b.x)], 1u);
        const unsigned gen = old / nloc;
        if (old + 1u == (gen + 1u) * nloc) {
            __builtin_amdgcn_fence(__ATOMIC_RELEASE, "agent");
            asm volatile("s_waitcnt vmcnt(0)" ::: "memory");
            const unsigned og = xb_add(&bar[XB_TOP], 1u);
            const unsigned tg = og / nx;
            if (og + 1u == (tg + 1u) * nx) xb_add(&bar[XB_TOPGEN], 1u);
            else XB_SPIN(xb_ld(&bar[XB_TOPGEN]) == tg, bar);
            __builtin_amdgcn_fence(__ATOMIC_ACQUIRE, "agent");
            xb_add(&bar[XB_XGEN(b.x)], 1u);
            asm volatile("s_waitcnt vmcnt(0)" ::: "memory");
        } else {
            XB_SPIN(xb_ld(&bar[XB_XGEN(b.x)]) == gen, bar);
            __builtin_amdgcn_fence(__ATOMIC_ACQUIRE, "agent");
            asm volatile("s_waitcnt vmcnt(0)" ::: "memory");
        }
    }
    __syncthreads();
}


struct Args { const float* in[22]; float* out; unsigned char* ws; int ph_lo, ph_hi; };
constexpr int N_PHASES = 14;

__global__ void __launch_bounds__(NTHREADS, 2) hybrid_fwd(Args args) {
    extern __shared__ __attribute__((aligned(16))) unsigned char lds_raw[];
    LAS unsigned char* lds = (LAS unsigned char*)lds_raw;
    cg::grid_group grid = cg::this_grid();
    Frame F;
    F.x = args.in[0]; F.c = args.in[1]; F.ctx = args.in[2]; F.c_ctx = args.in[3]; F.w_ada = args.in[4]; F.b_ada = args.in[5]; F.w_in = args.in[6]; F.b_in = args.in[7];
    F.mh_g = args.in[8]; F.conv_w = args.in[9]; F.conv_b = args.in[10]; F.conv_g = args.in[11]; F.conv_bb = args.in[12]; F.w_m = args.in[13]; F.w_c = args.in[14]; F.w_o = args.in[15];
    F.f1w13 = args.in[16]; F.f1w2 = args.in[17]; F.f2w13 = args.in[18]; F.f2w2 = args.in[19]; F.pg = args.in[20]; F.pb = args.in[21];
    F.out = args.out; unsigned char* ws = args.ws; F.ws = ws;
    F.mod = (float*)(ws + WS_MOD); F.bperm = (float*)(ws + WS_BPERM); F.OBUF = (float*)(ws + WS_OBUF); F.GATES = (float*)(ws + WS_GATES);
    F.W13A = (bf16_t*)(ws + WS_W13A); F.W2A = (bf16_t*)(ws + WS_W2A); F.WIN = (bf16_t*)(ws + WS_WIN); F.WM = (bf16_t*)(ws + WS_WM); F.WC = (bf16_t*)(ws + WS_WC); F.WO = (bf16_t*)(ws + WS_WO);
    F.W13B = (bf16_t*)(ws + WS_W13B); F.W2B = (bf16_t*)(ws + WS_W2B); F.ACTA = (bf16_t*)(ws + WS_ACTA); F.HBUF = (bf16_t*)(ws + WS_HBUF);
    F.KB = (bf16_t*)(ws + WS_KB); F.VB = (bf16_t*)(ws + WS_VB); F.QB = (bf16_t*)(ws + WS_QB); F.OB = (bf16_t*)(ws + WS_OB); F.UB = (bf16_t*)(ws + WS_UB);
    F.GM = (bf16_t*)(ws + WS_GM); F.GC = (bf16_t*)(ws + WS_GC); F.AC = (bf16_t*)(ws + WS_AC);
    float* PART = (float*)(ws + WS_GM); float* HF0 = (float*)(ws + WS_HBUF); float* HF1 = (float*)(ws + WS_OBUF); float* TB = (float*)(ws + WS_HBUF); bf16_t* MB = (bf16_t*)(ws + WS_VB);
    const int lo = args.ph_lo, hi = args.ph_hi, G = gridDim.x, bx = blockIdx.x;
#define IN(k) (lo <= (k) && (k) < hi)
#ifndef PROBE_SYNC
#define PROBE_SYNC 1
#endif
    XcdBarrier xbar; xbar.bar = (unsigned*)(ws + WS_BAR); xbar.x = 0; xbar.st = (volatile LAS unsigned*)(lds + LDS_BYTES - 64);
    if (threadIdx.x < 2) xbar.st[threadIdx.x] = 0u;
    __syncthreads();
    xbar = xcd_barrier_post((unsigned*)(ws + WS_BAR), (volatile LAS unsigned*)(lds + LDS_BYTES - 64));
#define SEAM(k) do { if (IN(k) && IN((k) + 1)) { for (int _s = 0; _s < PROBE_SYNC; ++_s) { if ((k) == 0) grid.sync(); else xcd_barrier(xbar); } } } while (0)

#ifndef PROBE_P0
#define PROBE_P0 1
#endif
    if (IN(0)) { for (int rep = 0; rep < PROBE_P0; ++rep) p0_prep(F, lds); } SEAM(0);
    if (IN(1)) { p_modin0(F); } SEAM(1);
    if (IN(2)) {
        pg8::Gemm g{F.ACTA, F.W13A, MT, 2 * DFF, D, D}; pg8::StaticOrder S; S.init(MT, 2 * DFF, G, bx); EpiSwiGLU E{F.HBUF};
        pg8::gemm_phase<EpiSwiGLU, pg8::StaticOrder, true, true>(lds, g, S, E); } SEAM(2);
    if (IN(3)) {
        { pg8::Gemm g{F.HBUF, F.W2A, MX, D, DFF, DFF}; pg8::StaticOrder S; S.init(MX, D, G, bx); EpiF32 E{F.OBUF};
          pg8::gemm_phase<EpiF32, pg8::StaticOrder, true, true>(lds, g, S, E); }
        { pg8::Gemm g{F.HBUF, F.W2A, MT, D, DFF / CTX_KSPLIT, DFF}; CtxSplitOrder S; S.G = G; S.c = bx; EpiPart E{PART};
          pg8::gemm_phase<EpiPart, CtxSplitOrder, true, true>(lds, g, S, E); } } SEAM(3);
#ifndef PROBE_P4
#define PROBE_P4 1
#endif
    if (IN(4)) { for (int rep = 0; rep < PROBE_P4; ++rep) p_residual<0>(F, 0.5f, MT, PART); } SEAM(4);
    if (IN(5)) {
        pg8::Gemm g{F.ACTA, F.WIN, MT, NINP, D, D}; InProjOrder S; S.init(G, bx);
        EpiInProj E{F.bperm, F.KB, F.VB, F.QB, F.OB, F.UB, F.GM, F.GC, F.GATES};
        pg8::gemm_phase<EpiInProj, InProjOrder, true, true>(lds, g, S, E); } SEAM(5);
    if (IN(6)) {
#ifndef PROBE_MLSTM
#define PROBE_MLSTM 1
#endif
#ifndef PROBE_CONV
#define PROBE_CONV 1
#endif
        for (int rep = 0; rep < PROBE_MLSTM; ++rep) for (int u = bx; u < 256; u += G) mlstm_unit(F, (u & 31) * 8 + (u >> 5), lds, HF0, HF1);
        for (int rep = 0; rep < PROBE_CONV; ++rep) for (int u = bx; u < 256; u += G) conv_unit(F, u, lds);
    } SEAM(6);
    if (IN(7)) { p_headnorm(F, HF0, HF1); } SEAM(7);
    if (IN(8)) {
        { pg8::Gemm g{F.AC, F.WC, MX, D, DCONV, DCONV}; pg8::StaticOrder S; S.init(MX, D, G, bx); EpiGateT E{TB, F.GC};
          pg8::gemm_phase<EpiGateT, pg8::StaticOrder, true, true>(lds, g, S, E); }
        { pg8::Gemm g{F.ACTA, F.WM, MX, D, DV, DV}; pg8::StaticOrder S; S.init(MX, D, G, bx); EpiMerge E{TB, F.GM, MB};
          pg8::gemm_phase<EpiMerge, pg8::StaticOrder, true, true>(lds, g, S, E); } } SEAM(8);
    if (IN(9)) {
        pg8::Gemm g{MB, F.WO, MX, D, D, D}; pg8::StaticOrder S; S.init(MX, D, G, bx); EpiF32 E{F.OBUF};
        pg8::gemm_phase<EpiF32, pg8::StaticOrder, true, true>(lds, g, S, E); } SEAM(9);
    if (IN(10)) { p_residual<1>(F, 1.0f, MX, PART); } SEAM(10);
    if (IN(11)) {
        pg8::Gemm g{F.ACTA, F.W13B, MX, 2 * DFF, D, D}; pg8::StaticOrder S; S.init(MX, 2 * DFF, G, bx); EpiSwiGLU E{F.HBUF};
        pg8::gemm_phase<EpiSwiGLU, pg8::StaticOrder, true, true>(lds, g, S, E); } SEAM(11);
    if (IN(12)) {
        pg8::Gemm g{F.HBUF, F.W2B, MX, D, DFF, DFF}; pg8::StaticOrder S; S.init(MX, D, G, bx); EpiF32 E{F.OBUF};
        pg8::gemm_phase<EpiF32, pg8::StaticOrder, true, true>(lds, g, S, E); } SEAM(12);
    if (IN(13)) { p_residual<2>(F, 0.5f, MX, PART); }
#undef IN
#undef SEAM
}

#ifndef MK_ONE_LAUNCH
#define MK_ONE_LAUNCH 1
#endif
extern "C" void kernel_launch(void* const* d_in, const int* in_sizes, int n_in, void* d_out, int out_size, void* d_ws, size_t ws_size, hipStream_t stream) {
    static int grid = 0;
    if (grid == 0) {
        if (n_in != 22 || out_size != MX * D || ws_size < WS_END) { fprintf(stderr, "kernel_launch: unexpected shapes (n_in %d out %d ws %zu, need %zu)\n", n_in, out_size, ws_size, (size_t)WS_END); grid = -1; return; }
        int dev = 0, cus = 0, per_cu = 0;
        (void)hipGetDevice(&dev); (void)hipDeviceGetAttribute(&cus, hipDeviceAttributeMultiprocessorCount, dev);
        if (hipFuncSetAttribute((const void*)hybrid_fwd, hipFuncAttributeMaxDynamicSharedMemorySize, LDS_BYTES) != hipSuccess) { fprintf(stderr, "kernel_launch: hipFuncSetAttribute failed\n"); grid = -1; return; }
        if (hipOccupancyMaxActiveBlocksPerMultiprocessor(&per_cu, (const void*)hybrid_fwd, NTHREADS, LDS_BYTES) != hipSuccess || per_cu < 1) { fprintf(stderr, "kernel_launch: occupancy query says %d\n", per_cu); (void)hipGetLastError(); per_cu = 1; }
        grid = cus * per_cu; if (grid > 256) grid = 256;
    }
    if (grid < 0) return;
    Args a{};
    for (int i = 0; i < 22; ++i) a.in[i] = (const float*)d_in[i];
    a.out = (float*)d_out; a.ws = (unsigned char*)d_ws;
    if (hipMemsetAsync((char*)d_ws + WS_BAR, 0, XCD_BAR_WORDS * 4, stream) != hipSuccess) { fprintf(stderr, "kernel_launch: memset of the barrier words failed\n"); return; }
#if MK_ONE_LAUNCH
    a.ph_lo = 0; a.ph_hi = N_PHASES;
    void* kargs[] = {&a};
    const hipError_t e = hipLaunchCooperativeKernel((const void*)hybrid_fwd, dim3(grid), dim3(NTHREADS), kargs, (size_t)LDS_BYTES, stream);
    if (e != hipSuccess) fprintf(stderr, "kernel_launch: cooperative launch failed: %s (grid %d)\n", hipGetErrorString(e), grid);
#else
    for (int p = 0; p < N_PHASES; ++p) { a.ph_lo = p; a.ph_hi = p + 1; hipLaunchKernelGGL(hybrid_fwd, dim3(grid), dim3(NTHREADS), LDS_BYTES, stream, a); }
#endif
}
```

Baseline: 2.320 ms.

## Fuse conv and mLSTM merge projections into one K-chained GEMM per tile

Phase 8 now runs the conv-branch and mLSTM-branch output projections as a single chained accumulation per output tile. The conv part is rescaled by the ratio of the two gates in the epilogue, then the mLSTM part accumulates on top, so the fp32 intermediate buffer write and read are dropped. Phase 3 folds the context split-K down-projection into the latent GEMM's schedule, removing one phase-internal tail. The gate-ratio rescale divides by a sigmoid gate, which adds some numerical risk. Workspace aliasing was changed and several probe macros were added.

```diff
diff --git a/kernel.hip b/kernel.hip
--- a/kernel.hip
+++ b/kernel.hip
@@ -15,8 +15,8 @@
 __host__ __device__ __forceinline__ void stage_rc(int b, int& R, int& C) { const int st = b / 1024, sb = b % 1024, swz = sb ^ (((sb >> 9) & 1) << 5); R = (st >> 1) * 16 + swz / 64; C = (st & 1) * 32 + (swz % 64) / 2; }
 __host__ __device__ __forceinline__ int perm32(int rho) { const int n = rho >> 4, i = rho & 15; return 8 * (i >> 2) + 4 * n + (i & 3); }
 
-struct Unit { int pm, pn, kp; };
-struct Gemm { const bf16_t* A; const bf16_t* Bt; int M, N, K, ld; };
+struct Unit { int pm, pn, kp, nt, g, keep, orow; };
+struct Gemm { const bf16_t* A; const bf16_t* Bt; int M, N, K, ld; const bf16_t* A1; const bf16_t* Bt1; };
 
 struct StaticOrder {
     int nM, nN, nwg, G, c;
@@ -25,7 +25,7 @@
         const long L = (long)i * G + c; if (L >= nwg) return false;
         int wgid = (int)L; { const int q = nwg / NXCD, r = nwg % NXCD, xcd = wgid % NXCD, off = wgid / NXCD; wgid = (xcd < r ? xcd * (q + 1) : r * (q + 1) + (xcd - r) * q) + off; }
         const int nig = WGM * nN, gid = wgid / nig, fm = gid * WGM, gsz = (nM - fm) < WGM ? (nM - fm) : WGM;
-        u.pm = fm + ((wgid % nig) % gsz); u.pn = (wgid % nig) / gsz; u.kp = 0; return true;
+        u.pm = fm + ((wgid % nig) % gsz); u.pn = (wgid % nig) / gsz; u.kp = 0; u.nt = 0; u.g = 0; u.keep = 0; u.orow = u.pm * BM; return true;
     }
     __device__ __forceinline__ void a_ready(const Unit&) const {}
     __device__ __forceinline__ void done(const Unit&) const {}
@@ -69,7 +69,7 @@
 #pragma unroll
                 for (int n = 0; n < 2; ++n) acc[a][b][m][n] = (f32x4){0.f, 0.f, 0.f, 0.f};
     bf16x8 At[4][2], B0[2][2], B1[2][2];
-    const char* cA = (const char*)g.A + (size_t)cur.pm * tstep + (size_t)cur.kp * K * 2; const char* cB = (const char*)g.Bt + (size_t)cur.pn * tstep + (size_t)cur.kp * K * 2;
+    const char* cA = (const char*)(cur.g ? g.A1 : g.A) + (size_t)cur.pm * tstep + (size_t)cur.kp * 2; const char* cB = (const char*)(cur.g ? g.Bt1 : g.Bt) + (size_t)cur.pn * tstep + (size_t)cur.kp * 2;
     S.a_ready(cur);
     if constexpr (SP2) {
         PG8_STAGE(PG8_SB(0, 0), cB, voffB); PG8_STAGE(PG8_SB(0, 1), cB + hstep, voffB); PG8_STAGE(PG8_SA(0, 0), cA, voffA); PG8_STAGE(PG8_SA(0, 1), cA + hstep, voffA);
@@ -86,9 +86,10 @@
     }
     for (;;) {
         const bool has_next = S.next(ui + 1, nxt);
-        const char* nA = has_next ? (const char*)g.A + (size_t)nxt.pm * tstep + (size_t)nxt.kp * K * 2 : cA; const char* nB = has_next ? (const char*)g.Bt + (size_t)nxt.pn * tstep + (size_t)nxt.kp * K * 2 : cB;
-        for (int t = 0; t < nt; t += 2) {
-            const bool last = (t == nt - 2);
+        const char* nA = has_next ? (const char*)(nxt.g ? g.A1 : g.A) + (size_t)nxt.pm * tstep + (size_t)nxt.kp * 2 : cA; const char* nB = has_next ? (const char*)(nxt.g ? g.Bt1 : g.Bt) + (size_t)nxt.pn * tstep + (size_t)nxt.kp * 2 : cB;
+        const int ntc = cur.nt > 0 ? cur.nt : nt;
+        for (int t = 0; t < ntc; t += 2) {
+            const bool last = (t == ntc - 2);
             const char* a1 = cA + (size_t)(t + 1) * kstep;
             const char* a2 = last ? nA : cA + (size_t)(t + 2) * kstep; const char* b2 = last ? nB : cB + (size_t)(t + 2) * kstep;
             const char* a3 = a2 + kstep; const char* b3 = b2 + kstep;
@@ -124,6 +125,7 @@
         if constexpr (ALIGN_EPI) { if (wr == 0) PG8_BAR; }
         if constexpr (!Epi::AFTER_DRAIN) { E(acc, cur, wr, wc, fr, fq); S.done(cur); }
         if (!has_next) break;
+        if (!cur.keep) {
 #pragma unroll
         for (int a = 0; a < 2; ++a)
 #pragma unroll
@@ -132,6 +134,7 @@
                 for (int m = 0; m < 4; ++m)
 #pragma unroll
                     for (int n = 0; n < 2; ++n) acc[a][b][m][n] = (f32x4){0.f, 0.f, 0.f, 0.f};
+        }
         cur = nxt; cA = nA; cB = nB; ++ui;
         if constexpr (ALIGN_EPI) { if (wr == 1) PG8_BAR; }
     }
@@ -210,11 +213,27 @@
             }
     }
 };
+struct EpiNull {
+    static constexpr bool PERM = true, AFTER_DRAIN = false;
+    float* C;
+    __device__ __forceinline__ void operator()(const f32x4 (&acc)[2][2][4][2], const pg8::Unit& u, int wr, int wc, int fr, int fq) const {
+        float s = 0.f;
+#pragma unroll
+        for (int ai = 0; ai < 2; ++ai)
+#pragma unroll
+            for (int bj = 0; bj < 2; ++bj)
+#pragma unroll
+                for (int m = 0; m < 4; ++m)
+#pragma unroll
+                    for (int n = 0; n < 2; ++n) s += acc[ai][bj][m][n][0] + acc[ai][bj][m][n][1] + acc[ai][bj][m][n][2] + acc[ai][bj][m][n][3];
+        if (s == 1.2345678e30f) C[u.pm] = s;
+    }
+};
 struct EpiF32 {
     static constexpr bool PERM = false, AFTER_DRAIN = false;
     float* C;
     __device__ __forceinline__ void operator()(const f32x4 (&acc)[2][2][4][2], const pg8::Unit& u, int wr, int wc, int fr, int fq) const {
-        const int row0 = u.pm * 256 + wr * 64 + fr, col0 = u.pn * 256 + wc * 32 + 4 * fq;
+        const int row0 = u.orow + wr * 64 + fr, col0 = u.pn * 256 + wc * 32 + 4 * fq;
 #pragma unroll
         for (int ai = 0; ai < 2; ++ai)
 #pragma unroll
@@ -223,38 +242,6 @@
                 for (int bj = 0; bj < 2; ++bj)
 #pragma unroll
                     for (int n = 0; n < 2; ++n) *(f32x4*)(rowp + bj * 128 + n * 16) = acc[ai][bj][m][n]; }
-    }
-};
-struct EpiGateT {
-    static constexpr bool PERM = false, AFTER_DRAIN = false;
-    float* T; const bf16_t* G;
-    __device__ __forceinline__ void operator()(const f32x4 (&acc)[2][2][4][2], const pg8::Unit& u, int wr, int wc, int fr, int fq) const {
-        const int row0 = u.pm * 256 + wr * 64 + fr, col0 = u.pn * 256 + wc * 32 + 4 * fq;
-#pragma unroll
-        for (int ai = 0; ai < 2; ++ai)
-#pragma unroll
-            for (int m = 0; m < 4; ++m) { const size_t ro = (size_t)(row0 + ai * 128 + m * 16) * D + col0;
-#pragma unroll
-                for (int bj = 0; bj < 2; ++bj)
-#pragma unroll
-                    for (int n = 0; n < 2; ++n) { const size_t o = ro + bj * 128 + n * 16; const u32x2 gv = *(const u32x2*)(G + o); const f32x4 a = acc[ai][bj][m][n];
-                        f32x4 r; r[0] = a[0] * bflo(gv.x); r[1] = a[1] * bfhi(gv.x); r[2] = a[2] * bflo(gv.y); r[3] = a[3] * bfhi(gv.y); *(f32x4*)(T + o) = r; } }
-    }
-};
-struct EpiMerge {
-    static constexpr bool PERM = false, AFTER_DRAIN = false;
-    const float* T; const bf16_t* G; bf16_t* O;
-    __device__ __forceinline__ void operator()(const f32x4 (&acc)[2][2][4][2], const pg8::Unit& u, int wr, int wc, int fr, int fq) const {
-        const int row0 = u.pm * 256 + wr * 64 + fr, col0 = u.pn * 256 + wc * 32 + 4 * fq;
-#pragma unroll
-        for (int ai = 0; ai < 2; ++ai)
-#pragma unroll
-            for (int m = 0; m < 4; ++m) { const size_t ro = (size_t)(row0 + ai * 128 + m * 16) * D + col0;
-#pragma unroll
-                for (int bj = 0; bj < 2; ++bj)
-#pragma unroll
-                    for (int n = 0; n < 2; ++n) { const size_t o = ro + bj * 128 + n * 16; const u32x2 gv = *(const u32x2*)(G + o); const f32x4 t = *(const f32x4*)(T + o); const f32x4 a = acc[ai][bj][m][n];
-                        u32x2 w; w.x = pk2(a[0] * bflo(gv.x) + t[0], a[1] * bfhi(gv.x) + t[1]); w.y = pk2(a[2] * bflo(gv.y) + t[2], a[3] * bfhi(gv.y) + t[3]); *(u32x2*)(O + o) = w; } }
     }
 };
 struct EpiInProj {
@@ -319,36 +306,60 @@
     __device__ bool next(int i, pg8::Unit& u) const {
         if (so.next(i, u)) return true;
         const long L = (long)i * so.G + so.c - so.nwg; if (L >= 26) return false;
-        const int j = (int)L % 13; u.pm = 32 + (int)L / 13; u.pn = j < 12 ? j : 48; u.kp = 0; return true;
+        const int j = (int)L % 13; u.pm = 32 + (int)L / 13; u.pn = j < 12 ? j : 48; u.kp = 0; u.nt = 0; u.g = 0; u.keep = 0; u.orow = u.pm * 256; return true;
     }
     __device__ __forceinline__ void a_ready(const pg8::Unit&) const {}
     __device__ __forceinline__ void done(const pg8::Unit&) const {}
 };
 
 constexpr int CTX_KSPLIT = 11;
-struct CtxSplitOrder {
-    int G, c;
+struct FfnDownOrder {
+    pg8::StaticOrder so;
+    __device__ void init(int G, int c) { so.init(MX, D, G, c); }
     __device__ bool next(int i, pg8::Unit& u) const {
-        const long L = (long)i * G + c; if (L >= 16 * CTX_KSPLIT) return false;
-        const int t = (int)L / CTX_KSPLIT; u.kp = (int)L % CTX_KSPLIT; u.pm = 32 + (t >> 3); u.pn = t & 7; return true;
+        if (so.next(i, u)) return true;
+        const long L = (long)i * so.G + so.c - so.nwg; if (L >= 16 * CTX_KSPLIT) return false;
+        const int t = (int)L / CTX_KSPLIT, p = (int)L % CTX_KSPLIT; u.kp = p * (DFF / CTX_KSPLIT); u.pm = 32 + (t >> 3); u.pn = t & 7; u.nt = DFF / CTX_KSPLIT / 64; u.g = 0; u.keep = 0; u.orow = MX + p * MC + (t >> 3) * 256; return true;
     }
     __device__ __forceinline__ void a_ready(const pg8::Unit&) const {}
     __device__ __forceinline__ void done(const pg8::Unit&) const {}
 };
-struct EpiPart {
-    static constexpr bool PERM = false, AFTER_DRAIN = false;
-    float* P;
-    __device__ __forceinline__ void operator()(const f32x4 (&acc)[2][2][4][2], const pg8::Unit& u, int wr, int wc, int fr, int fq) const {
-        const int row0 = (u.pm - 32) * 256 + wr * 64 + fr, col0 = u.pn * 256 + wc * 32 + 4 * fq;
-        float* base = P + (size_t)u.kp * MC * D;
+struct MergeOrder {
+    pg8::StaticOrder so;
+    __device__ void init(int G, int c) { so.init(MX, D, G, c); }
+    __device__ bool next(int i, pg8::Unit& u) const {
+        if (!so.next(i >> 1, u)) return false;
+        if (i & 1) { u.g = 1; u.nt = DV / 64; u.keep = 0; } else { u.g = 0; u.nt = DCONV / 64; u.keep = 1; }
+        return true;
+    }
+    __device__ __forceinline__ void a_ready(const pg8::Unit&) const {}
+    __device__ __forceinline__ void done(const pg8::Unit&) const {}
+};
+struct EpiMerge2 {
+    static constexpr bool PERM = true, AFTER_DRAIN = false;
+    const bf16_t* GC; const bf16_t* GM; bf16_t* O;
+    __device__ __forceinline__ void operator()(f32x4 (&acc)[2][2][4][2], const pg8::Unit& u, int wr, int wc, int fr, int fq) const {
+        const int row0 = u.pm * 256 + wr * 64 + fr, col0 = u.pn * 256 + wc * 32 + 8 * fq;
 #pragma unroll
         for (int ai = 0; ai < 2; ++ai)
 #pragma unroll
-            for (int m = 0; m < 4; ++m) { float* rowp = base + (size_t)(row0 + ai * 128 + m * 16) * D + col0;
-#pragma unroll
-                for (int bj = 0; bj < 2; ++bj)
-#pragma unroll
-                    for (int n = 0; n < 2; ++n) *(f32x4*)(rowp + bj * 128 + n * 16) = acc[ai][bj][m][n]; }
+            for (int m = 0; m < 4; ++m)
+#pragma unroll
+                for (int bj = 0; bj < 2; ++bj) {
+                    const size_t o = (size_t)(row0 + ai * 128 + m * 16) * D + col0 + bj * 128;
+                    const u32x4 gm = *(const u32x4*)(GM + o);
+                    float g[8]; g[0] = bflo(gm.x); g[1] = bfhi(gm.x); g[2] = bflo(gm.y); g[3] = bfhi(gm.y); g[4] = bflo(gm.z); g[5] = bfhi(gm.z); g[6] = bflo(gm.w); g[7] = bfhi(gm.w);
+                    if (u.g == 0) {
+                        const u32x4 gc = *(const u32x4*)(GC + o);
+                        float c[8]; c[0] = bflo(gc.x); c[1] = bfhi(gc.x); c[2] = bflo(gc.y); c[3] = bfhi(gc.y); c[4] = bflo(gc.z); c[5] = bfhi(gc.z); c[6] = bflo(gc.w); c[7] = bfhi(gc.w);
+#pragma unroll
+                        for (int j = 0; j < 4; ++j) { acc[ai][bj][m][0][j] *= c[j] / g[j]; acc[ai][bj][m][1][j] *= c[4 + j] / g[4 + j]; }
+                    } else {
+                        const f32x4 a0 = acc[ai][bj][m][0], a1 = acc[ai][bj][m][1];
+                        u32x4 w; w.x = pk2(a0[0] * g[0], a0[1] * g[1]); w.y = pk2(a0[2] * g[2], a0[3] * g[3]); w.z = pk2(a1[0] * g[4], a1[1] * g[5]); w.w = pk2(a1[2] * g[6], a1[3] * g[7]);
+                        *(u32x4*)(O + o) = w;
+                    }
+                }
     }
 };
 
@@ -394,7 +405,7 @@
     }
     __syncthreads();
 }
-__device__ __forceinline__ void cvt_tile(const float* W, int Nsrc, bf16_t* Bt, int K, int k0, int n0, int mode) {
+__device__ __forceinline__ void cvt_tile(const float* W, int Nsrc, bf16_t* Bt, int ldb, int k0, int n0, int mode) {
     const int tid = threadIdx.x, n4 = tid & 63, kgrp = tid >> 6;
     const int n = n0 + 4 * n4, src = map_col(mode, n), kb = k0 + 8 * kgrp;
     f32x4 v[8];
@@ -407,7 +418,7 @@
     }
 #pragma unroll
     for (int c = 0; c < 4; ++c) { u32x4 w; w.x = pk2(v[0][c], v[1][c]); w.y = pk2(v[2][c], v[3][c]); w.z = pk2(v[4][c], v[5][c]); w.w = pk2(v[6][c], v[7][c]);
-        *(u32x4*)(Bt + (size_t)(n + c) * K + kb) = w; }
+        *(u32x4*)(Bt + (size_t)(n + c) * ldb + kb) = w; }
 }
 __device__ __forceinline__ void p0_prep(const Frame& F, LAS unsigned char* lds) {
     for (int g = blockIdx.x; g < 256; g += gridDim.x) adaln_group(F, g, lds);
@@ -424,7 +435,7 @@
         else if ((t -= T5) < T6) { W = F.f2w13; Bt = F.W13B; Nsrc = 2 * DFF; K = D; Np = 2 * DFF; mode = 1; }
         else { t -= T6; W = F.f2w2; Bt = F.W2B; Nsrc = D; K = DFF; Np = D; mode = 0; }
         const int ntn = Np / 256, tn = t % ntn, tk = t / ntn;
-        cvt_tile(W, Nsrc, Bt, K, tk * 64, tn * 256, mode);
+        cvt_tile(W, Nsrc, Bt, (Bt == F.WC) ? D : K, tk * 64, tn * 256, mode);
     }
 }
 
@@ -471,7 +482,7 @@
         if (SUB < 2) store_modin(v, modr, SUB + 1, F.ACTA + (size_t)row * D, lane);
     }
 }
-__device__ __forceinline__ void p_headnorm(const Frame& F, const float* HF0, const float* HF1) {
+__device__ __forceinline__ void p_headnorm(const Frame& F, const float* HF0, const float* HF1, bf16_t* AM) {
     const int lane = threadIdx.x & 63, wv = threadIdx.x >> 6;
     for (int row = blockIdx.x * NWAVES + wv; row < MX; row += gridDim.x * NWAVES) {
 #pragma unroll
@@ -484,7 +495,7 @@
             const f32x4 g = *(const f32x4*)(F.mh_g + hh * 256 + lane * 4); const u32x2 so = *(const u32x2*)(F.OB + o);
             v = v * rstd * g;
             u32x2 w; w.x = pk2(v[0] * bflo(so.x), v[1] * bfhi(so.x)); w.y = pk2(v[2] * bflo(so.y), v[3] * bfhi(so.y));
-            *(u32x2*)(F.ACTA + o) = w;
+            *(u32x2*)(AM + o) = w;
         }
     }
 }
@@ -495,12 +506,30 @@
 __device__ __forceinline__ int chunk_row0(int cc, int dir, int b) { if (cc < 2) { const int ci = dir ? 1 - cc : cc; return MX + b * CTXL + ci * 128; } const int xi = dir ? 33 - cc : cc - 2; return b * SEQ + xi * 128; }
 __device__ __forceinline__ unsigned short hsel(const u32x4& v, int i) { const unsigned w = (i >> 1) == 0 ? v.x : (i >> 1) == 1 ? v.y : (i >> 1) == 2 ? v.z : v.w; return (unsigned short)((i & 1) ? (w >> 16) : (w & 0xffffu)); }
 
+__device__ __forceinline__ float ml_scan(const float (&gi)[2], const float (&gf)[2], float m_run, int lane, LAS float* cU) {
+    LAS float* cM = cU + 128; LAS float* cB = cU + 256; LAS float* cW = cU + 384; LAS float* cS = cU + 512;
+    const float lf0 = logsig(gf[0]), lf1 = logsig(gf[1]), p = lf0 + lf1; float incl = p;
+#pragma unroll
+    for (int o = 1; o < 64; o <<= 1) { const float t = __shfl_up(incl, o); if (lane >= o) incl += t; }
+    const float b0 = incl - p + lf0, b1 = incl, u0 = gi[0] - b0, u1 = gi[1] - b1;
+    float im = fmaxf(u0, u1);
+#pragma unroll
+    for (int o = 1; o < 64; o <<= 1) { const float t = __shfl_up(im, o); if (lane >= o) im = fmaxf(im, t); }
+    float ex = __shfl_up(im, 1); if (lane == 0) ex = -INFINITY;
+    const float pm0 = fmaxf(ex, u0), pm1 = fmaxf(pm0, u1);
+    const float g = __shfl(b1, 63), pml = __shfl(pm1, 63);
+    const float Ml = fmaxf(m_run, pml);
+    *(LAS f32x2v*)(cU + 2 * lane) = (f32x2v){u0, u1}; *(LAS f32x2v*)(cM + 2 * lane) = (f32x2v){fmaxf(m_run, pm0), fmaxf(m_run, pm1)};
+    *(LAS f32x2v*)(cB + 2 * lane) = (f32x2v){b0, b1}; *(LAS f32x2v*)(cW + 2 * lane) = (f32x2v){__expf(u0 - Ml), __expf(u1 - Ml)};
+    if (lane == 0) { cS[0] = __expf(m_run - Ml); cS[1] = m_run; }
+    return g + Ml;
+}
 __device__ __forceinline__ void mlstm_unit(const Frame& F, int unit, LAS unsigned char* lds, float* HF0, float* HF1) {
     const int tid = threadIdx.x, lane = tid & 63, w = __builtin_amdgcn_readfirstlane(tid >> 6), l15 = lane & 15, q = lane >> 4;
     const int dir = unit >> 7, b = (unit >> 6) & 1, h = (unit >> 3) & 7, sl = unit & 7;
     LAS bf16_t* sQ = (LAS bf16_t*)(lds + L_Q); LAS bf16_t* sK = (LAS bf16_t*)(lds + L_K); LAS bf16_t* sKt = (LAS bf16_t*)(lds + L_KT);
     LAS bf16_t* sVt = (LAS bf16_t*)(lds + L_VT); LAS bf16_t* sCt = (LAS bf16_t*)(lds + L_CT);
-    LAS float* sU = (LAS float*)(lds + L_ARR); LAS float* sM = sU + 128; LAS float* sB = sU + 256; LAS float* sW = sU + 384; LAS float* sS = sU + 512;
+    LAS float* sU = (LAS float*)(lds + L_ARR);
     float* HF = dir ? HF1 : HF0;
     for (int i = tid; i < 16 * LP; i += NTHREADS) sVt[32 * LP + i] = (i < LP) ? (bf16_t)0x3F80 : (bf16_t)0;
     for (int i = tid; i < 48 * LP; i += NTHREADS) sCt[i] = 0;
@@ -516,9 +545,11 @@
     gi[0] = gi[1] = gf[0] = gf[1] = 0.f;
 #define ML_LOAD(cc) do { const int _r0 = chunk_row0((cc), dir, b); \
         _Pragma("unroll") for (int r = 0; r < 4; ++r) { const int j = 4 * rg + r; const size_t row = (size_t)(_r0 + (dir ? 127 - j : j)); \
-            kreg[r] = *(const u32x4*)(F.KB + row * DQK + kcol); if ((cc) >= 2) qreg[r] = *(const u32x4*)(F.QB + row * DQK + kcol); vreg[r] = *(const unsigned*)(F.VB + row * DV + vcol); } \
-        if (w == 0) { _Pragma("unroll") for (int e = 0; e < 2; ++e) { const int j = 2 * lane + e; const size_t row = (size_t)(_r0 + (dir ? 127 - j : j)); gi[e] = F.GATES[row * 32 + gcol]; gf[e] = F.GATES[row * 32 + gcol + 8]; } } } while (0)
+            kreg[r] = *(const u32x4*)(F.KB + row * DQK + kcol); if ((cc) >= 2) qreg[r] = *(const u32x4*)(F.QB + row * DQK + kcol); vreg[r] = *(const unsigned*)(F.VB + row * DV + vcol); } } while (0)
+#define ML_LOADG(cc) do { const int _r0 = chunk_row0((cc), dir, b); \
+        _Pragma("unroll") for (int e = 0; e < 2; ++e) { const int j = 2 * lane + e; const size_t row = (size_t)(_r0 + (dir ? 127 - j : j)); gi[e] = F.GATES[row * 32 + gcol]; gf[e] = F.GATES[row * 32 + gcol + 8]; } } while (0)
     ML_LOAD(0);
+    if (w == 0) { ML_LOADG(0); m_run = ml_scan(gi, gf, m_run, lane, sU); ML_LOADG(1); }
     for (int cc = 0; cc < 34; ++cc) {
         const bool isx = cc >= 2;
         const int row0 = chunk_row0(cc, dir, b);
@@ -532,25 +563,10 @@
             wv.x = (i ? (vreg[0] >> 16) : (vreg[0] & 0xffffu)) | ((i ? (vreg[1] >> 16) : (vreg[1] & 0xffffu)) << 16);
             wv.y = (i ? (vreg[2] >> 16) : (vreg[2] & 0xffffu)) | ((i ? (vreg[3] >> 16) : (vreg[3] & 0xffffu)) << 16);
             *(LAS u32x2*)(sVt + e * LP + 4 * rg) = wv; }
-        if (w == 0) {
-            const float lf0 = logsig(gf[0]), lf1 = logsig(gf[1]), p = lf0 + lf1; float incl = p;
-#pragma unroll
-            for (int o = 1; o < 64; o <<= 1) { const float t = __shfl_up(incl, o); if (lane >= o) incl += t; }
-            const float b0 = incl - p + lf0, b1 = incl, u0 = gi[0] - b0, u1 = gi[1] - b1;
-            float im = fmaxf(u0, u1);
-#pragma unroll
-            for (int o = 1; o < 64; o <<= 1) { const float t = __shfl_up(im, o); if (lane >= o) im = fmaxf(im, t); }
-            float ex = __shfl_up(im, 1); if (lane == 0) ex = -INFINITY;
-            const float pm0 = fmaxf(ex, u0), pm1 = fmaxf(pm0, u1);
-            const float g = __shfl(b1, 63), pml = __shfl(pm1, 63);
-            const float Ml = fmaxf(m_run, pml);
-            sU[2 * lane] = u0; sU[2 * lane + 1] = u1; sM[2 * lane] = fmaxf(m_run, pm0); sM[2 * lane + 1] = fmaxf(m_run, pm1);
-            sB[2 * lane] = b0; sB[2 * lane + 1] = b1; sW[2 * lane] = expf(u0 - Ml); sW[2 * lane + 1] = expf(u1 - Ml);
-            if (lane == 0) { sS[0] = expf(m_run - Ml); sS[1] = m_run; }
-            m_run = g + Ml;
-        }
         if (cc + 1 < 34) ML_LOAD(cc + 1);
         __syncthreads();
+        if (w == 0 && cc + 1 < 34) { m_run = ml_scan(gi, gf, m_run, lane, sU + ((cc + 1) & 1) * 528); if (cc + 2 < 34) ML_LOADG(cc + 2); }
+        LAS float* cU = sU + (cc & 1) * 528; LAS float* cM = cU + 128; LAS float* cB = cU + 256; LAS float* cW = cU + 384; LAS float* cS = cU + 512;
         if (isx) {
             bf16x8 qf[4];
 #pragma unroll
@@ -562,17 +578,17 @@
             for (int ks = 0; ks < 4; ++ks)
 #pragma unroll
                 for (int nt = 0; nt < 3; ++nt) { const bf16x8 bfr = *(const LAS bf16x8*)(sCt + (16 * nt + l15) * LP + 32 * ks + 8 * q); accO[nt] = __builtin_amdgcn_mfma_f32_16x16x32_bf16(qf[ks], bfr, accO[nt], 0, 0, 0); }
-            const float m_old = sS[1];
-#pragma unroll
-            for (int i = 0; i < 4; ++i) { const float wi = __expf(m_old - sM[16 * w + 4 * q + i]);
+            const float m_old = cS[1];
+#pragma unroll
+            for (int i = 0; i < 4; ++i) { const float wi = __expf(m_old - cM[16 * w + 4 * q + i]);
 #pragma unroll
                 for (int nt = 0; nt < 3; ++nt) accO[nt][i] *= wi; }
-            const float Mj = sM[16 * w + l15];
+            const float Mj = cM[16 * w + l15];
             for (int mt = 0; mt <= w; ++mt) {
                 f32x4 s = (f32x4){0.f, 0.f, 0.f, 0.f};
 #pragma unroll
                 for (int ks = 0; ks < 4; ++ks) { const bf16x8 a = *(const LAS bf16x8*)(sK + (16 * mt + l15) * LP + 32 * ks + 8 * q); s = __builtin_amdgcn_mfma_f32_16x16x32_bf16(a, qf[ks], s, 0, 0, 0); }
-                const f32x4 uu = *(const LAS f32x4*)(sU + 16 * mt + 4 * q);
+                const f32x4 uu = *(const LAS f32x4*)(cU + 16 * mt + 4 * q);
                 float pv[4];
 #pragma unroll
                 for (int i = 0; i < 4; ++i) { const float e = s[i] * __expf(uu[i] - Mj); pv[i] = (mt == w && (4 * q + i) > l15) ? 0.f : e; }
@@ -590,20 +606,20 @@
             for (int i = 0; i < 4; ++i) {
                 const int j = 16 * w + 4 * q + i;
                 const float den = __shfl(accO[2][i], lane & 48);
-                const float dd = fmaxf(fabsf(den), __expf(-(sB[j] + sM[j]))), inv = 1.f / dd;
+                const float dd = fmaxf(fabsf(den), __expf(-(cB[j] + cM[j]))), inv = 1.f / dd;
                 float* hp = HF + (size_t)(row0 + (dir ? 127 - j : j)) * DV + h * 256 + sl * 32 + l15;
                 hp[0] = accO[0][i] * inv; hp[16] = accO[1][i] * inv;
             }
         }
         {
-            const float decay = sS[0];
+            const float decay = cS[0];
 #pragma unroll
             for (int nt = 0; nt < 3; ++nt) accC[nt] = accC[nt] * decay;
             const int d = 16 * w + l15;
 #pragma unroll
             for (int ks = 0; ks < 4; ++ks) {
                 const u32x4 kv = *(const LAS u32x4*)(sKt + d * LP + 8 * ((4 * ks + q) ^ ((d >> 3) & 7)));
-                const f32x4 w0 = *(const LAS f32x4*)(sW + 32 * ks + 8 * q), w1 = *(const LAS f32x4*)(sW + 32 * ks + 8 * q + 4);
+                const f32x4 w0 = *(const LAS f32x4*)(cW + 32 * ks + 8 * q), w1 = *(const LAS f32x4*)(cW + 32 * ks + 8 * q + 4);
                 u32x4 av; av.x = pk2(bflo(kv.x) * w0[0], bfhi(kv.x) * w0[1]); av.y = pk2(bflo(kv.y) * w0[2], bfhi(kv.y) * w0[3]);
                 av.z = pk2(bflo(kv.z) * w1[0], bfhi(kv.z) * w1[1]); av.w = pk2(bflo(kv.w) * w1[2], bfhi(kv.w) * w1[3]);
                 const bf16x8 a = __builtin_bit_cast(bf16x8, av);
@@ -616,6 +632,7 @@
         for (int nt = 0; nt < 3; ++nt) { u32x2 wv; wv.x = pk2(accC[nt][0], accC[nt][1]); wv.y = pk2(accC[nt][2], accC[nt][3]); *(LAS u32x2*)(sCt + (16 * nt + l15) * LP + 16 * w + 4 * q) = wv; }
     }
 #undef ML_LOAD
+#undef ML_LOADG
     __syncthreads();
 }
 
@@ -663,12 +680,12 @@
         stat[2 * tid] = mean; stat[2 * tid + 1] = rsqrtf(var + LN_EPS); }
     __syncthreads();
     const f32x2v lg = *(const f32x2v*)(F.conv_g + c0), lb = *(const f32x2v*)(F.conv_bb + c0);
-    bf16_t* ap = F.AC + (size_t)(b * SEQ + r * 64 + half * 32) * DCONV + c0;
+    bf16_t* ap = F.AC + (size_t)(b * SEQ + r * 64 + half * 32) * D + c0;
 #pragma unroll
     for (int j = 0; j < 32; ++j) {
         const float mean = stat[2 * j], rstd = stat[2 * j + 1];
         const float a0 = (y0[j] - mean) * rstd * lg.x + lb.x, a1 = (y1[j] - mean) * rstd * lg.y + lb.y;
-        *(unsigned*)(ap + (size_t)j * DCONV) = pk2(a0 * sigm(a0), a1 * sigm(a1));
+        *(unsigned*)(ap + (size_t)j * D) = pk2(a0 * sigm(a0), a1 * sigm(a1));
     }
     __syncthreads();
 }
@@ -743,6 +760,15 @@
 }
 
 
+#ifndef PROBE_P3
+#define PROBE_P3 1
+#endif
+#ifndef PROBE_P89
+#define PROBE_P89 1
+#endif
+#ifndef PROBE_ROWS
+#define PROBE_ROWS 1
+#endif
 struct Args { const float* in[22]; float* out; unsigned char* ws; int ph_lo, ph_hi; };
 constexpr int N_PHASES = 14;
 
@@ -756,11 +782,11 @@
     F.f1w13 = args.in[16]; F.f1w2 = args.in[17]; F.f2w13 = args.in[18]; F.f2w2 = args.in[19]; F.pg = args.in[20]; F.pb = args.in[21];
     F.out = args.out; unsigned char* ws = args.ws; F.ws = ws;
     F.mod = (float*)(ws + WS_MOD); F.bperm = (float*)(ws + WS_BPERM); F.OBUF = (float*)(ws + WS_OBUF); F.GATES = (float*)(ws + WS_GATES);
-    F.W13A = (bf16_t*)(ws + WS_W13A); F.W2A = (bf16_t*)(ws + WS_W2A); F.WIN = (bf16_t*)(ws + WS_WIN); F.WM = (bf16_t*)(ws + WS_WM); F.WC = (bf16_t*)(ws + WS_WC); F.WO = (bf16_t*)(ws + WS_WO);
+    F.W13A = (bf16_t*)(ws + WS_W13A); F.W2A = (bf16_t*)(ws + WS_W2A); F.WIN = (bf16_t*)(ws + WS_WIN); F.WM = (bf16_t*)(ws + WS_WM); F.WC = (bf16_t*)(ws + WS_AC);     F.WO = (bf16_t*)(ws + WS_WO);
     F.W13B = (bf16_t*)(ws + WS_W13B); F.W2B = (bf16_t*)(ws + WS_W2B); F.ACTA = (bf16_t*)(ws + WS_ACTA); F.HBUF = (bf16_t*)(ws + WS_HBUF);
     F.KB = (bf16_t*)(ws + WS_KB); F.VB = (bf16_t*)(ws + WS_VB); F.QB = (bf16_t*)(ws + WS_QB); F.OB = (bf16_t*)(ws + WS_OB); F.UB = (bf16_t*)(ws + WS_UB);
-    F.GM = (bf16_t*)(ws + WS_GM); F.GC = (bf16_t*)(ws + WS_GC); F.AC = (bf16_t*)(ws + WS_AC);
-    float* PART = (float*)(ws + WS_GM); float* HF0 = (float*)(ws + WS_HBUF); float* HF1 = (float*)(ws + WS_OBUF); float* TB = (float*)(ws + WS_HBUF); bf16_t* MB = (bf16_t*)(ws + WS_VB);
+    F.GM = (bf16_t*)(ws + WS_GM); F.GC = (bf16_t*)(ws + WS_GC); F.AC = (bf16_t*)(ws + WS_ACTA);
+    float* PART = (float*)(ws + WS_OBUF) + (size_t)MX * D; float* HF0 = (float*)(ws + WS_HBUF); float* HF1 = (float*)(ws + WS_OBUF); bf16_t* AM = (bf16_t*)(ws + WS_KB); bf16_t* MB = (bf16_t*)(ws + WS_QB);
     const int lo = args.ph_lo, hi = args.ph_hi, G = gridDim.x, bx = blockIdx.x;
 #define IN(k) (lo <= (k) && (k) < hi)
 #ifndef PROBE_SYNC
@@ -770,21 +796,22 @@
     if (threadIdx.x < 2) xbar.st[threadIdx.x] = 0u;
     __syncthreads();
     xbar = xcd_barrier_post((unsigned*)(ws + WS_BAR), (volatile LAS unsigned*)(lds + LDS_BYTES - 64));
-#define SEAM(k) do { if (IN(k) && IN((k) + 1)) { for (int _s = 0; _s < PROBE_SYNC; ++_s) { if ((k) == 0) grid.sync(); else xcd_barrier(xbar); } } } while (0)
+#define SEAM(k) do { if (IN(k) && IN((k) + 1)) { for (int _s = 0; _s < PROBE_SYNC; ++_s) { if ((k) == 0 && lo < 0) grid.sync(); else xcd_barrier(xbar); } } } while (0)
 
 #ifndef PROBE_P0
 #define PROBE_P0 1
 #endif
     if (IN(0)) { for (int rep = 0; rep < PROBE_P0; ++rep) p0_prep(F, lds); } SEAM(0);
-    if (IN(1)) { p_modin0(F); } SEAM(1);
+    if (IN(1)) { for (int rep = 0; rep < PROBE_ROWS; ++rep) p_modin0(F); } SEAM(1);
     if (IN(2)) {
         pg8::Gemm g{F.ACTA, F.W13A, MT, 2 * DFF, D, D}; pg8::StaticOrder S; S.init(MT, 2 * DFF, G, bx); EpiSwiGLU E{F.HBUF};
-        pg8::gemm_phase<EpiSwiGLU, pg8::StaticOrder, true, true>(lds, g, S, E); } SEAM(2);
+#ifndef PROBE_P2
+#define PROBE_P2 1
+#endif
+        for (int rep = 0; rep < PROBE_P2; ++rep) pg8::gemm_phase<EpiSwiGLU, pg8::StaticOrder, true, true>(lds, g, S, E); } SEAM(2);
     if (IN(3)) {
-        { pg8::Gemm g{F.HBUF, F.W2A, MX, D, DFF, DFF}; pg8::StaticOrder S; S.init(MX, D, G, bx); EpiF32 E{F.OBUF};
-          pg8::gemm_phase<EpiF32, pg8::StaticOrder, true, true>(lds, g, S, E); }
-        { pg8::Gemm g{F.HBUF, F.W2A, MT, D, DFF / CTX_KSPLIT, DFF}; CtxSplitOrder S; S.G = G; S.c = bx; EpiPart E{PART};
-          pg8::gemm_phase<EpiPart, CtxSplitOrder, true, true>(lds, g, S, E); } } SEAM(3);
+        pg8::Gemm g{F.HBUF, F.W2A, MT, D, DFF, DFF}; FfnDownOrder S; S.init(G, bx); EpiF32 E{F.OBUF};
+        pg8::gemm_phase<EpiF32, FfnDownOrder, true, true>(lds, g, S, E); } SEAM(3);
 #ifndef PROBE_P4
 #define PROBE_P4 1
 #endif
@@ -792,6 +819,9 @@
     if (IN(5)) {
         pg8::Gemm g{F.ACTA, F.WIN, MT, NINP, D, D}; InProjOrder S; S.init(G, bx);
         EpiInProj E{F.bperm, F.KB, F.VB, F.QB, F.OB, F.UB, F.GM, F.GC, F.GATES};
+#ifndef PROBE_P5
+#define PROBE_P5 1
+#endif
         pg8::gemm_phase<EpiInProj, InProjOrder, true, true>(lds, g, S, E); } SEAM(5);
     if (IN(6)) {
 #ifndef PROBE_MLSTM
@@ -803,23 +833,33 @@
         for (int rep = 0; rep < PROBE_MLSTM; ++rep) for (int u = bx; u < 256; u += G) mlstm_unit(F, (u & 31) * 8 + (u >> 5), lds, HF0, HF1);
         for (int rep = 0; rep < PROBE_CONV; ++rep) for (int u = bx; u < 256; u += G) conv_unit(F, u, lds);
     } SEAM(6);
-    if (IN(7)) { p_headnorm(F, HF0, HF1); } SEAM(7);
+    if (IN(7)) { for (int rep = 0; rep < PROBE_ROWS; ++rep) p_headnorm(F, HF0, HF1, AM); } SEAM(7);
     if (IN(8)) {
-        { pg8::Gemm g{F.AC, F.WC, MX, D, DCONV, DCONV}; pg8::StaticOrder S; S.init(MX, D, G, bx); EpiGateT E{TB, F.GC};
-          pg8::gemm_phase<EpiGateT, pg8::StaticOrder, true, true>(lds, g, S, E); }
-        { pg8::Gemm g{F.ACTA, F.WM, MX, D, DV, DV}; pg8::StaticOrder S; S.init(MX, D, G, bx); EpiMerge E{TB, F.GM, MB};
-          pg8::gemm_phase<EpiMerge, pg8::StaticOrder, true, true>(lds, g, S, E); } } SEAM(8);
+        pg8::Gemm g{F.AC, F.WC, MX, D, DCONV, D, AM, F.WM}; MergeOrder S; S.init(G, bx); EpiMerge2 E{F.GC, F.GM, MB};
+        pg8::gemm_phase<EpiMerge2, MergeOrder, true, true>(lds, g, S, E); } SEAM(8);
     if (IN(9)) {
         pg8::Gemm g{MB, F.WO, MX, D, D, D}; pg8::StaticOrder S; S.init(MX, D, G, bx); EpiF32 E{F.OBUF};
         pg8::gemm_phase<EpiF32, pg8::StaticOrder, true, true>(lds, g, S, E); } SEAM(9);
     if (IN(10)) { p_residual<1>(F, 1.0f, MX, PART); } SEAM(10);
     if (IN(11)) {
         pg8::Gemm g{F.ACTA, F.W13B, MX, 2 * DFF, D, D}; pg8::StaticOrder S; S.init(MX, 2 * DFF, G, bx); EpiSwiGLU E{F.HBUF};
-        pg8::gemm_phase<EpiSwiGLU, pg8::StaticOrder, true, true>(lds, g, S, E); } SEAM(11);
+#ifndef PROBE_P11
+#define PROBE_P11 1
+#endif
+        for (int rep = 0; rep < PROBE_P11; ++rep) pg8::gemm_phase<EpiSwiGLU, pg8::StaticOrder, true, true>(lds, g, S, E); } SEAM(11);
     if (IN(12)) {
         pg8::Gemm g{F.HBUF, F.W2B, MX, D, DFF, DFF}; pg8::StaticOrder S; S.init(MX, D, G, bx); EpiF32 E{F.OBUF};
-        pg8::gemm_phase<EpiF32, pg8::StaticOrder, true, true>(lds, g, S, E); } SEAM(12);
+#ifndef PROBE_P12
+#define PROBE_P12 1
+#endif
+        for (int rep = 0; rep < PROBE_P12; ++rep) pg8::gemm_phase<EpiF32, pg8::StaticOrder, true, true>(lds, g, S, E); } SEAM(12);
     if (IN(13)) { p_residual<2>(F, 0.5f, MX, PART); }
+#ifdef PROBE_EXTRA
+    if (IN(20)) { pg8::Gemm g{F.ACTA, F.W13B, MX, 2 * DFF, D, D}; pg8::StaticOrder S; S.init(MX, 2 * DFF, G, bx); EpiNull E{F.OBUF};
+        pg8::gemm_phase<EpiNull, pg8::StaticOrder, true, true>(lds, g, S, E); }
+    if (IN(21)) { pg8::Gemm g{F.ACTA, F.W13B, MX, 2 * DFF, D / 2, D}; pg8::StaticOrder S; S.init(MX, 2 * DFF, G, bx); EpiNull E{F.OBUF};
+        pg8::gemm_phase<EpiNull, pg8::StaticOrder, true, true>(lds, g, S, E); }
+#endif
 #undef IN
 #undef SEAM
 }
@@ -847,6 +887,9 @@
     void* kargs[] = {&a};
     const hipError_t e = hipLaunchCooperativeKernel((const void*)hybrid_fwd, dim3(grid), dim3(NTHREADS), kargs, (size_t)LDS_BYTES, stream);
     if (e != hipSuccess) fprintf(stderr, "kernel_launch: cooperative launch failed: %s (grid %d)\n", hipGetErrorString(e), grid);
+#ifdef PROBE_EXTRA
+    { const int ph[] = {PROBE_EXTRA}; for (int p : ph) { a.ph_lo = p; a.ph_hi = p + 1; hipLaunchKernelGGL(hybrid_fwd, dim3(grid), dim3(NTHREADS), LDS_BYTES, stream, a); } }
+#endif
 #else
     for (int p = 0; p < N_PHASES; ++p) { a.ph_lo = p; a.ph_hi = p + 1; hipLaunchKernelGGL(hybrid_fwd, dim3(grid), dim3(NTHREADS), LDS_BYTES, stream, a); }
 #endif
```

Measured after the change: 2.215 ms. -4.5%, faster.
